# Performance work log

Hardware: AMD Instinct MI355X
Metric: run time of the kernel (lower is better)

Reference implementation:

```python
"""Hybrid decoder trunk: DEPTH layers, each a single pre-RMSNorm mixer sub-layer with three parallel head groups
(MoBA block-sparse attention, NSA native sparse attention, S5 diagonal state-space) that all read the same
normalised input. They are fed by ONE combined input projection and merged by concatenation into ONE output
projection. Each branch output is multiplied by its own SiLU gate path (Mamba-block widening).

Inputs:  x (BATCH, SEQ, D_MODEL) float32 plus per-layer parameters stacked on a leading DEPTH axis.
Output:  (BATCH, SEQ, D_MODEL) residual stream after DEPTH layers.
"""
import math
import jax, jax.numpy as jnp
from jax import lax
import numpy as np

D_MODEL = 2048
BATCH = 4
SEQ = 4096
DEPTH = 2

MIX_WIDTH = D_MODEL
HEAD_DIM = 128
ROPE_DIM = HEAD_DIM // 4
ROPE_THETA = 500000.0
EPS = 1e-6

MOBA_HEADS = 4
MOBA_WIDTH = MOBA_HEADS * HEAD_DIM
MOBA_BLOCK = 256
MOBA_TOPK = 3
MOBA_Q_CHUNK = 32

NSA_HEADS = 4
NSA_WIDTH = NSA_HEADS * HEAD_DIM
NSA_KV_WIDTH = HEAD_DIM
NSA_CMP_LEN = 32
NSA_CMP_STRIDE = 16
NSA_SEL_BLOCK = 64
NSA_SEL_TOPN = 16
NSA_WINDOW = 512
NSA_Q_CHUNK = 64

S5_WIDTH = 1024
S5_GROUP = 16
S5_GROUPS = S5_WIDTH // S5_GROUP
S5_STATE = 64

IN_SPLITS = (MOBA_WIDTH, MOBA_WIDTH, MOBA_WIDTH, MOBA_WIDTH,
             NSA_WIDTH,
             NSA_KV_WIDTH, NSA_KV_WIDTH, NSA_KV_WIDTH, NSA_KV_WIDTH,
             NSA_KV_WIDTH, NSA_KV_WIDTH,
             NSA_HEADS * 3, NSA_WIDTH,
             S5_WIDTH, S5_WIDTH)
IN_WIDTH = 4 * MOBA_WIDTH + 2 * NSA_WIDTH + 6 * NSA_KV_WIDTH + NSA_HEADS * 3 + 2 * S5_WIDTH


def rms_norm(x, w):
    xf = x.astype(jnp.float32)
    y = xf * lax.rsqrt(jnp.mean(xf * xf, axis=-1, keepdims=True) + EPS)
    return (y * w.astype(jnp.float32)).astype(x.dtype)


def rope_tables(pos):
    inv = ROPE_THETA ** (-jnp.arange(0, ROPE_DIM, 2, dtype=jnp.float32) / ROPE_DIM)
    ang = pos.astype(jnp.float32)[:, None] * inv[None, :]
    return jnp.cos(ang), jnp.sin(ang)


def apply_rope(x, cos, sin):
    half = ROPE_DIM // 2
    x1, x2, xp = x[..., :half], x[..., half:ROPE_DIM], x[..., ROPE_DIM:]
    c, s = cos.astype(x.dtype), sin.astype(x.dtype)
    return jnp.concatenate([x1 * c - x2 * s, x2 * c + x1 * s, xp], axis=-1)


def moba_attention(q, k, v):
    """q, k, v: (B, H, S, Dh), QK-normed and rotated. Each query gates fully-past 256-blocks by
    q . mean(k over block), keeps top-min(3, #past) plus its own block (causal), gathers their K/V."""
    b, h, s, dh = q.shape
    nb = -(-s // MOBA_BLOCK)
    pad = nb * MOBA_BLOCK - s
    kp = jnp.pad(k, ((0, 0), (0, 0), (0, pad), (0, 0)))
    vp = jnp.pad(v, ((0, 0), (0, 0), (0, pad), (0, 0)))
    kb = kp.reshape(b, h, nb, MOBA_BLOCK, dh)
    vb = vp.reshape(b, h, nb, MOBA_BLOCK, dh)
    k_mean = jnp.mean(kb.astype(jnp.float32), axis=3)
    topk = min(MOBA_TOPK, nb)
    n_sel = topk * MOBA_BLOCK
    scale = dh ** -0.5
    bi = jnp.arange(b)[:, None, None, None]
    hi = jnp.arange(h)[None, :, None, None]
    blk = jnp.arange(nb)

    def chunk(c):
        start = c * MOBA_Q_CHUNK
        t = start + jnp.arange(MOBA_Q_CHUNK)
        own = start // MOBA_BLOCK
        qc = lax.dynamic_slice_in_dim(q, start, MOBA_Q_CHUNK, axis=2)
        gate = jnp.einsum('bhqd,bhnd->bhqn', qc.astype(jnp.float32), k_mean)
        gate = jnp.where(blk < own, gate, -jnp.inf)
        _, idx = lax.top_k(gate, topk)
        keep = idx < own
        k_sel = kb[bi, hi, idx]
        v_sel = vb[bi, hi, idx]
        s_sel = jnp.einsum('bhqd,bhqnkd->bhqnk', qc, k_sel).astype(jnp.float32) * scale
        s_sel = jnp.where(keep[..., None], s_sel, -jnp.inf).reshape(b, h, MOBA_Q_CHUNK, n_sel)
        k_own = lax.dynamic_slice_in_dim(kp, own * MOBA_BLOCK, MOBA_BLOCK, axis=2)
        v_own = lax.dynamic_slice_in_dim(vp, own * MOBA_BLOCK, MOBA_BLOCK, axis=2)
        s_own = jnp.einsum('bhqd,bhkd->bhqk', qc, k_own).astype(jnp.float32) * scale
        kpos = own * MOBA_BLOCK + jnp.arange(MOBA_BLOCK)
        s_own = jnp.where(kpos[None, :] <= t[:, None], s_own, -jnp.inf)
        p = jax.nn.softmax(jnp.concatenate([s_sel, s_own], axis=-1), axis=-1).astype(v.dtype)
        p_sel = p[..., :n_sel].reshape(b, h, MOBA_Q_CHUNK, topk, MOBA_BLOCK)
        return (jnp.einsum('bhqnk,bhqnkd->bhqd', p_sel, v_sel)
                + jnp.einsum('bhqk,bhkd->bhqd', p[..., n_sel:], v_own))

    out = lax.map(chunk, jnp.arange(s // MOBA_Q_CHUNK))
    return out.transpose(1, 2, 0, 3, 4).reshape(b, h, s, dh)


def nsa_attention(q, kc_tok, vc_tok, ks, vs, kw, vw, gates, kc_norm, pe_k, pe_v,
                  ck_w1, ck_w2, cv_w1, cv_w2):
    """q: (B,H,S,Dh) normed+rotated; kc_tok/vc_tok: (B,S,Dh) raw tokens for compression;
    ks, kw: (B,S,Dh) normed+rotated; vs, vw: (B,S,Dh); gates: (B,H,S,3) sigmoid gates."""
    b, h, s, dh = q.shape
    scale = dh ** -0.5
    t_all = jnp.arange(s)
    n_cmp = (s - NSA_CMP_LEN) // NSA_CMP_STRIDE + 1
    tok = np.arange(n_cmp)[:, None] * NSA_CMP_STRIDE + np.arange(NSA_CMP_LEN)[None, :]
    end = tok[:, -1]

    def compress(x_tok, pe, w1, w2):
        blocks = (x_tok[:, tok] + pe).reshape(b, n_cmp, NSA_CMP_LEN * dh)
        return jax.nn.gelu(blocks @ w1) @ w2

    k_cmp = compress(kc_tok, pe_k, ck_w1, ck_w2)
    v_cmp = compress(vc_tok, pe_v, cv_w1, cv_w2)
    cos_c, sin_c = rope_tables(jnp.asarray(end, jnp.float32))
    k_cmp = apply_rope(rms_norm(k_cmp, kc_norm), cos_c, sin_c)
    valid = jnp.asarray(end)[None, :] <= t_all[:, None]
    s_cmp = jnp.einsum('bhsd,bnd->bhsn', q, k_cmp).astype(jnp.float32) * scale
    p_cmp = jax.nn.softmax(jnp.where(valid, s_cmp, jnp.float32(-1e30)), axis=-1)
    p_cmp = jnp.where(valid, p_cmp, 0.0)
    o_cmp = jnp.einsum('bhsn,bnd->bhsd', p_cmp.astype(v_cmp.dtype), v_cmp)
    n_sel = s // NSA_SEL_BLOCK
    ci = np.arange(n_cmp)[:, None] * NSA_CMP_STRIDE
    sj = np.arange(n_sel)[None, :] * NSA_SEL_BLOCK
    overlap = ((ci < sj + NSA_SEL_BLOCK) & (ci + NSA_CMP_LEN > sj)).astype(np.float32)
    imp = jnp.einsum('bhsn,nj->bsj', p_cmp, jnp.asarray(overlap))
    n_top = min(NSA_SEL_TOPN, n_sel)
    ks_b = ks.reshape(b, n_sel, NSA_SEL_BLOCK, dh)
    vs_b = vs.reshape(b, n_sel, NSA_SEL_BLOCK, dh)
    kw_pad = jnp.pad(kw, ((0, 0), (NSA_WINDOW, 0), (0, 0)))
    vw_pad = jnp.pad(vw, ((0, 0), (NSA_WINDOW, 0), (0, 0)))
    bi = jnp.arange(b)[:, None, None]
    sel_ids = jnp.arange(n_sel)[None, :]

    def chunk(c):
        start = c * NSA_Q_CHUNK
        t = start + jnp.arange(NSA_Q_CHUNK)
        qc = lax.dynamic_slice_in_dim(q, start, NSA_Q_CHUNK, axis=2)
        cur = (t // NSA_SEL_BLOCK)[:, None]
        score = lax.dynamic_slice_in_dim(imp, start, NSA_Q_CHUNK, axis=1)
        score = jnp.where(sel_ids <= cur, score, -jnp.inf)
        forced = (sel_ids == 0) | (sel_ids == cur) | (sel_ids == cur - 1)
        score = jnp.where(forced, jnp.inf, score)
        _, idx = lax.top_k(score, n_top)
        kpos = idx[..., None] * NSA_SEL_BLOCK + jnp.arange(NSA_SEL_BLOCK)
        smask = kpos <= t[None, :, None, None]
        k_g = ks_b[bi, idx]
        v_g = vs_b[bi, idx]
        s_sel = jnp.einsum('bhqd,bqnkd->bhqnk', qc, k_g).astype(jnp.float32) * scale
        s_sel = jnp.where(smask[:, None], s_sel, -jnp.inf).reshape(b, h, NSA_Q_CHUNK, n_top * NSA_SEL_BLOCK)
        p_sel = jax.nn.softmax(s_sel, axis=-1).astype(vs.dtype).reshape(b, h, NSA_Q_CHUNK, n_top, NSA_SEL_BLOCK)
        o_sel = jnp.einsum('bhqnk,bqnkd->bhqd', p_sel, v_g)
        k_win = lax.dynamic_slice_in_dim(kw_pad, start, NSA_WINDOW + NSA_Q_CHUNK, axis=1)
        v_win = lax.dynamic_slice_in_dim(vw_pad, start, NSA_WINDOW + NSA_Q_CHUNK, axis=1)
        wpos = start - NSA_WINDOW + jnp.arange(NSA_WINDOW + NSA_Q_CHUNK)
        wmask = ((wpos[None, :] <= t[:, None]) & (wpos[None, :] > t[:, None] - NSA_WINDOW)
                 & (wpos[None, :] >= 0))
        s_win = jnp.einsum('bhqd,bkd->bhqk', qc, k_win).astype(jnp.float32) * scale
        p_win = jax.nn.softmax(jnp.where(wmask, s_win, -jnp.inf), axis=-1).astype(vw.dtype)
        o_win = jnp.einsum('bhqk,bkd->bhqd', p_win, v_win)
        return o_sel, o_win

    o_sel, o_win = lax.map(chunk, jnp.arange(s // NSA_Q_CHUNK))
    o_sel = o_sel.transpose(1, 2, 0, 3, 4).reshape(b, h, s, dh)
    o_win = o_win.transpose(1, 2, 0, 3, 4).reshape(b, h, s, dh)
    g = gates.astype(q.dtype)
    return g[..., 0:1] * o_cmp + g[..., 1:2] * o_sel + g[..., 2:3] * o_win


def _complex_affine_combine(e1, e2):
    a1r, a1i, b1r, b1i = e1
    a2r, a2i, b2r, b2i = e2
    return (a2r * a1r - a2i * a1i,
            a2r * a1i + a2i * a1r,
            a2r * b1r - a2i * b1i + b2r,
            a2r * b1i + a2i * b1r + b2i)


def s5_ssm(u, a_re, a_im, b_re, b_im, c_re, c_im, d, log_dt):
    """u: (B,S,S5_WIDTH). Per channel group g: x_t = Abar x_{t-1} + Bbar u_t (complex diag, ZOH),
    y_t = Re(C x_t) + D u_t. Returns (B,S,S5_WIDTH)."""
    bsz, s, _ = u.shape
    uf = u.astype(jnp.float32)
    ug = uf.reshape(bsz, s, S5_GROUPS, S5_GROUP)
    dt = jnp.exp(log_dt.astype(jnp.float32))[:, None]
    ar, ai = a_re.astype(jnp.float32), a_im.astype(jnp.float32)
    mag = jnp.exp(dt * ar)
    ang = dt * ai
    abar_r, abar_i = mag * jnp.cos(ang), mag * jnp.sin(ang)
    nr, ni = abar_r - 1.0, abar_i
    den = ar * ar + ai * ai
    fr = (nr * ar + ni * ai) / den
    fi = (ni * ar - nr * ai) / den
    br, bim = b_re.astype(jnp.float32), b_im.astype(jnp.float32)
    bbar_r = fr[..., None] * br - fi[..., None] * bim
    bbar_i = fr[..., None] * bim + fi[..., None] * br
    bu_r = jnp.einsum('bsgc,gpc->sbgp', ug, bbar_r)
    bu_i = jnp.einsum('bsgc,gpc->sbgp', ug, bbar_i)
    a_r = jnp.broadcast_to(abar_r, (s, 1, S5_GROUPS, S5_STATE))
    a_i = jnp.broadcast_to(abar_i, (s, 1, S5_GROUPS, S5_STATE))
    _, _, x_r, x_i = lax.associative_scan(_complex_affine_combine, (a_r, a_i, bu_r, bu_i), axis=0)
    y = (jnp.einsum('sbgp,gcp->bsgc', x_r, c_re.astype(jnp.float32))
         - jnp.einsum('sbgp,gcp->bsgc', x_i, c_im.astype(jnp.float32)))
    y = y.reshape(bsz, s, S5_WIDTH) + d.astype(jnp.float32) * uf
    return y.astype(u.dtype)


def hybrid_layer(x, norm_w, w_in, w_out, moba_q_norm, moba_k_norm, nsa_q_norm, nsa_kc_norm,
                 nsa_ks_norm, nsa_kw_norm, nsa_pe_k, nsa_pe_v, nsa_cmp_k_w1, nsa_cmp_k_w2,
                 nsa_cmp_v_w1, nsa_cmp_v_w2, s5_a_re, s5_a_im, s5_b_re, s5_b_im, s5_c_re, s5_c_im,
                 s5_d, s5_log_dt, s5_glu_w):
    b, s, _ = x.shape
    hdn = rms_norm(x, norm_w)
    proj = hdn @ w_in
    offsets = np.cumsum(IN_SPLITS)[:-1].tolist()
    (mq, mk, mv, mz, nq, nkc, nvc, nks, nvs, nkw, nvw, ng, nz, su, sz) = jnp.split(proj, offsets, axis=-1)
    cos, sin = rope_tables(jnp.arange(s, dtype=jnp.float32))

    def heads(t, n):
        return t.reshape(b, s, n, HEAD_DIM).transpose(0, 2, 1, 3)

    mq = apply_rope(rms_norm(heads(mq, MOBA_HEADS), moba_q_norm), cos, sin)
    mk = apply_rope(rms_norm(heads(mk, MOBA_HEADS), moba_k_norm), cos, sin)
    o_moba = moba_attention(mq, mk, heads(mv, MOBA_HEADS))
    o_moba = o_moba.transpose(0, 2, 1, 3).reshape(b, s, MOBA_WIDTH)
    nq = apply_rope(rms_norm(heads(nq, NSA_HEADS), nsa_q_norm), cos, sin)
    nks = apply_rope(rms_norm(nks, nsa_ks_norm), cos, sin)
    nkw = apply_rope(rms_norm(nkw, nsa_kw_norm), cos, sin)
    gates = jax.nn.sigmoid(ng).reshape(b, s, NSA_HEADS, 3).transpose(0, 2, 1, 3)
    o_nsa = nsa_attention(nq, nkc, nvc, nks, nvs, nkw, nvw, gates, nsa_kc_norm, nsa_pe_k, nsa_pe_v,
                          nsa_cmp_k_w1, nsa_cmp_k_w2, nsa_cmp_v_w1, nsa_cmp_v_w2)
    o_nsa = o_nsa.transpose(0, 2, 1, 3).reshape(b, s, NSA_WIDTH)
    y5 = jax.nn.gelu(s5_ssm(su, s5_a_re, s5_a_im, s5_b_re, s5_b_im, s5_c_re, s5_c_im, s5_d, s5_log_dt))
    o_s5 = y5 * jax.nn.sigmoid(y5 @ s5_glu_w)
    mixed = jnp.concatenate([o_moba * jax.nn.silu(mz), o_nsa * jax.nn.silu(nz), o_s5 * jax.nn.silu(sz)], axis=-1)
    return x + mixed @ w_out


def setup_inputs(seed: int = 0) -> dict:
    key = jax.random.key(seed)
    k = jax.random.split(key, 32)
    f32 = jnp.float32
    L = DEPTH

    def nrm(kk, shape, scale):
        return scale * jax.random.normal(kk, shape, f32)

    n_idx = jnp.arange(S5_STATE, dtype=f32)[None, None, :]
    return {
        "x": jax.random.normal(k[0], (BATCH, SEQ, D_MODEL), f32),
        "norm_w": 1.0 + nrm(k[1], (L, D_MODEL), 0.02),
        "w_in": nrm(k[2], (L, D_MODEL, IN_WIDTH), D_MODEL ** -0.5),
        "w_out": nrm(k[3], (L, MIX_WIDTH, D_MODEL), MIX_WIDTH ** -0.5),
        "moba_q_norm": 1.0 + nrm(k[4], (L, HEAD_DIM), 0.02),
        "moba_k_norm": 1.0 + nrm(k[5], (L, HEAD_DIM), 0.02),
        "nsa_q_norm": 1.0 + nrm(k[6], (L, HEAD_DIM), 0.02),
        "nsa_kc_norm": 1.0 + nrm(k[7], (L, HEAD_DIM), 0.02),
        "nsa_ks_norm": 1.0 + nrm(k[8], (L, HEAD_DIM), 0.02),
        "nsa_kw_norm": 1.0 + nrm(k[9], (L, HEAD_DIM), 0.02),
        "nsa_pe_k": nrm(k[10], (L, NSA_CMP_LEN, HEAD_DIM), 0.1),
        "nsa_pe_v": nrm(k[11], (L, NSA_CMP_LEN, HEAD_DIM), 0.1),
        "nsa_cmp_k_w1": nrm(k[12], (L, NSA_CMP_LEN * HEAD_DIM, HEAD_DIM), (NSA_CMP_LEN * HEAD_DIM) ** -0.5),
        "nsa_cmp_k_w2": nrm(k[13], (L, HEAD_DIM, HEAD_DIM), HEAD_DIM ** -0.5),
        "nsa_cmp_v_w1": nrm(k[14], (L, NSA_CMP_LEN * HEAD_DIM, HEAD_DIM), (NSA_CMP_LEN * HEAD_DIM) ** -0.5),
        "nsa_cmp_v_w2": nrm(k[15], (L, HEAD_DIM, HEAD_DIM), HEAD_DIM ** -0.5),
        "s5_a_re": -0.5 * jnp.exp(nrm(k[16], (L, S5_GROUPS, S5_STATE), 0.01)),
        "s5_a_im": math.pi * n_idx + nrm(k[17], (L, S5_GROUPS, S5_STATE), 0.01),
        "s5_b_re": nrm(k[18], (L, S5_GROUPS, S5_STATE, S5_GROUP), (2 * S5_GROUP) ** -0.5),
        "s5_b_im": nrm(k[19], (L, S5_GROUPS, S5_STATE, S5_GROUP), (2 * S5_GROUP) ** -0.5),
        "s5_c_re": nrm(k[20], (L, S5_GROUPS, S5_GROUP, S5_STATE), S5_STATE ** -0.5),
        "s5_c_im": nrm(k[21], (L, S5_GROUPS, S5_GROUP, S5_STATE), S5_STATE ** -0.5),
        "s5_d": nrm(k[22], (L, S5_WIDTH), 1.0),
        "s5_log_dt": jax.random.uniform(k[23], (L, S5_GROUPS), f32, math.log(0.001), math.log(0.1)),
        "s5_glu_w": nrm(k[24], (L, S5_WIDTH, S5_WIDTH), S5_WIDTH ** -0.5),
    }


def reference(x, norm_w, w_in, w_out, moba_q_norm, moba_k_norm, nsa_q_norm, nsa_kc_norm,
              nsa_ks_norm, nsa_kw_norm, nsa_pe_k, nsa_pe_v, nsa_cmp_k_w1, nsa_cmp_k_w2,
              nsa_cmp_v_w1, nsa_cmp_v_w2, s5_a_re, s5_a_im, s5_b_re, s5_b_im, s5_c_re, s5_c_im,
              s5_d, s5_log_dt, s5_glu_w):
    for l in range(DEPTH):
        x = hybrid_layer(x, norm_w[l], w_in[l], w_out[l], moba_q_norm[l], moba_k_norm[l],
                         nsa_q_norm[l], nsa_kc_norm[l], nsa_ks_norm[l], nsa_kw_norm[l],
                         nsa_pe_k[l], nsa_pe_v[l], nsa_cmp_k_w1[l], nsa_cmp_k_w2[l],
                         nsa_cmp_v_w1[l], nsa_cmp_v_w2[l], s5_a_re[l], s5_a_im[l], s5_b_re[l],
                         s5_b_im[l], s5_c_re[l], s5_c_im[l], s5_d[l], s5_log_dt[l], s5_glu_w[l])
    return x
```

## Files before the change

### kernel.hip

```cpp
#include <hip/hip_runtime.h>
#include <stdint.h>
#include <cstdio>

typedef unsigned short bf16;
typedef short bf16x8 __attribute__((ext_vector_type(8)));
typedef float f32x4 __attribute__((ext_vector_type(4)));
typedef unsigned u32x4 __attribute__((ext_vector_type(4)));
typedef unsigned u32x2 __attribute__((ext_vector_type(2)));
#define LAS __attribute__((address_space(3)))
__device__ __forceinline__ int otid() { int t = threadIdx.x; asm volatile("" : "+v"(t)); return t; }

constexpr int NB = 4, SEQ = 4096, DM = 2048, NT = NB * SEQ, NL = 2;
constexpr int INW = 5900;
constexpr int NP = 5888;
constexpr int O_MQ = 0, O_MK = 512, O_MV = 1024, O_MZ = 1536, O_NQ = 2048, O_KC = 2560, O_VC = 2688, O_KS = 2816, O_VS = 2944,
              O_KW = 3072, O_VW = 3200, O_NZ = 3328, O_SU = 3840, O_SZ = 4864;
constexpr int SRC_NG = 3328;
constexpr int NCMP = 255;
constexpr float EPSN = 1e-6f;
constexpr float SCALE = 0.08838834764831845f;

constexpr size_t MiB = 1u << 20;
constexpr size_t WS_CTL = 0;
constexpr size_t WS_WIN = 1 * MiB;
constexpr size_t WIN_BYTES = (size_t)NP * DM * 2;
constexpr size_t WS_WOUT = WS_WIN + 2 * WIN_BYTES;
constexpr size_t WOUT_BYTES = (size_t)DM * DM * 2;
constexpr size_t WS_GLU = WS_WOUT + 2 * WOUT_BYTES;
constexpr size_t GLU_BYTES = (size_t)1024 * 1024 * 2;
constexpr size_t WS_XB = WS_GLU + 2 * GLU_BYTES;
constexpr size_t WS_PROJ = WS_XB + (size_t)NT * DM * 2;
constexpr size_t WS_MIXED = WS_PROJ + (size_t)NT * NP * 2;
constexpr size_t WS_Y5 = WS_MIXED + (size_t)NT * DM * 2;
constexpr size_t WS_SSQP = WS_Y5 + (size_t)NT * 1024 * 2;
constexpr size_t WS_GATES = WS_SSQP + (size_t)NT * 32 * 4;
constexpr size_t WS_ROPE = WS_GATES + 1 * MiB;
constexpr size_t WS_RS = WS_ROPE + 512 * 1024;
constexpr size_t WS_KMEAN = WS_ROPE + 1 * MiB;
constexpr size_t WS_CMP = WS_KMEAN + 1 * MiB;
constexpr size_t WS_HID = WS_CMP + 1 * MiB;
constexpr size_t WS_CMPB = WS_HID + 1 * MiB;
constexpr size_t WS_ORDER = WS_CMPB + 1 * MiB;
constexpr size_t WS_S5K = WS_ORDER + 1 * MiB;
constexpr size_t WS_S5P1 = WS_S5K + 5 * MiB;
constexpr size_t WS_S5P2 = WS_S5P1 + 32 * MiB;
constexpr size_t WS_S5AL = WS_S5P2 + 32 * MiB;
constexpr size_t WS_W1F = WS_S5AL + 1 * MiB;
constexpr size_t WS_CST = WS_W1F + 4 * MiB;
constexpr size_t WS_WGF = WS_CST + 1 * MiB;
constexpr size_t WS_W2F = WS_WGF + 1 * MiB;
constexpr size_t WS_END = WS_W2F + 1 * MiB;
static_assert(WS_END <= 536870912ull, "workspace map exceeds 512 MiB");
constexpr size_t SUG_OFF = (size_t)256 * 256 * 128;

__device__ const double INVF[16] = {1.0, 0.44036660267178046, 0.19392274474868576, 0.08539710028576561, 0.03760603093086393,
    0.016560440080994446, 0.007292664737217109, 0.003211445994752591, 0.001414213562373095, 0.000622772421914596,
    0.0002742481756762073, 0.00012076973741146504, 5.318295896944988e-05, 2.341999896140934e-05, 1.031338537721246e-05,
    4.5416704806078695e-06};

__device__ __forceinline__ void dsincos(double a, double& s, double& c) {
    const double k = rint(a * 0.63661977236758134308);
    double r = fma(-k, 1.57079632679489655800e+00, a);
    r = fma(-k, 6.12323399573676603587e-17, r);
    const double r2 = r * r;
    double sp = 1.0 / 6227020800.0;
    sp = fma(sp, r2, -1.0 / 39916800.0); sp = fma(sp, r2, 1.0 / 362880.0); sp = fma(sp, r2, -1.0 / 5040.0);
    sp = fma(sp, r2, 1.0 / 120.0); sp = fma(sp, r2, -1.0 / 6.0); sp = fma(sp, r2, 1.0);
    const double sn = sp * r;
    double cp = -1.0 / 87178291200.0;
    cp = fma(cp, r2, 1.0 / 479001600.0); cp = fma(cp, r2, -1.0 / 3628800.0); cp = fma(cp, r2, 1.0 / 40320.0);
    cp = fma(cp, r2, -1.0 / 720.0); cp = fma(cp, r2, 1.0 / 24.0); cp = fma(cp, r2, -0.5); cp = fma(cp, r2, 1.0);
    const long long q = (long long)k & 3;
    if (q == 0) { s = sn; c = cp; } else if (q == 1) { s = cp; c = -sn; } else if (q == 2) { s = -sn; c = -cp; } else { s = -cp; c = sn; }
}
__device__ __forceinline__ float wave_sum(float v) {
#pragma unroll
    for (int o = 1; o < 64; o <<= 1) v += __shfl_xor(v, o);
    return v;
}
__device__ __forceinline__ float wave_max(float v) {
#pragma unroll
    for (int o = 1; o < 64; o <<= 1) v = fmaxf(v, __shfl_xor(v, o));
    return v;
}
__device__ __forceinline__ float sigmoidf_(float x) { return __builtin_amdgcn_rcpf(1.0f + __builtin_amdgcn_exp2f(-1.4426950408889634f * x)); }
__device__ __forceinline__ float siluf_(float x) { return x * sigmoidf_(x); }
__device__ __forceinline__ float geluf_(float x) { return x * sigmoidf_(1.5957691216057308f * (x + 0.044715f * x * x * x)); }
__device__ __forceinline__ float bf2f(bf16 b) { return __uint_as_float((unsigned)b << 16); }
__device__ __forceinline__ unsigned f2bf(float f) { const unsigned u = __float_as_uint(f); return (u + 0x7fffu + ((u >> 16) & 1u)) >> 16; }
__device__ __forceinline__ unsigned pk2(float lo, float hi) { return f2bf(lo) | (f2bf(hi) << 16); }
__device__ __forceinline__ float2 ld2(const bf16* p, int lane) { const unsigned w = ((const unsigned*)p)[lane]; return make_float2(__uint_as_float(w << 16), __uint_as_float(w & 0xffff0000u)); }

namespace pg8 {
constexpr int BM = 256, BK = 64, HALF = 128, HTB = HALF * BK * 2, STAGE_BYTES = 8 * HTB, NXCD = 8, WGM = 8;
__host__ __device__ __forceinline__ int lds_byte(int r, int c) { const int st = (r >> 4) * 2 + (c >> 5), rr = r & 15, cc = c & 31, ob = rr * 64 + cc * 2; return st * 1024 + (ob ^ (((ob >> 9) & 1) << 5)); }
__host__ __device__ __forceinline__ void stage_rc(int b, int& R, int& C) { const int st = b / 1024, sb = b % 1024, swz = sb ^ (((sb >> 9) & 1) << 5); R = (st >> 1) * 16 + swz / 64; C = (st & 1) * 32 + (swz % 64) / 2; }
__host__ __device__ __forceinline__ int perm32(int rho) { const int n = rho >> 4, i = rho & 15; return 8 * (i >> 2) + 4 * n + (i & 3); }
struct Unit { int pm, pn; };
struct Gemm { const bf16* A; const bf16* Bt; int M, N, K, lda; };
struct StaticOrder {
    int nM, nN, nwg, G, c, permN;
    __host__ __device__ void init(int M, int N, int G_, int c_, int permN_ = 0) { nM = M / BM; nN = N / BM; nwg = nM * nN; G = G_; c = c_; permN = permN_; }
    __host__ __device__ bool next(int i, Unit& u) const {
        const long L = (long)i * G + c; if (L >= nwg) return false;
        int wgid = (int)L; { const int q = nwg / NXCD, r = nwg % NXCD, xcd = wgid % NXCD, off = wgid / NXCD; wgid = (xcd < r ? xcd * (q + 1) : r * (q + 1) + (xcd - r) * q) + off; }
        const int nig = WGM * nN, gid = wgid / nig, fm = gid * WGM, gsz = (nM - fm) < WGM ? (nM - fm) : WGM;
        u.pm = fm + ((wgid % nig) % gsz); u.pn = (wgid % nig) / gsz;
        if (permN) u.pn = (int)((u.pn < 12 ? (0x14dc50c9a403169ull >> (5 * u.pn)) : (0x5a2a456071d1e6ull >> (5 * (u.pn - 12)))) & 31ull);
        return true;
    }
};
__device__ __forceinline__ unsigned cvt_pk_bf16(float lo, float hi) { unsigned r; asm volatile("v_cvt_pk_bf16_f32 %0, %1, %2" : "=v"(r) : "v"(lo), "v"(hi)); return r; }

template <class Epi, class Sched>
__device__ __forceinline__ void gemm_phase(LAS unsigned char* lds, const Gemm g, const Sched& S, const Epi& E) {
    constexpr bool ALIGN_EPI = true;
    const int tid = otid(), wid = __builtin_amdgcn_readfirstlane(tid >> 6), lane = tid & 63, wr = wid >> 2, wc = wid & 3, fr = lane & 15, fq = lane >> 4;
    const int K = g.K, nt = K / BK;
    unsigned voffA[2], voffB[2];
#pragma unroll
    for (int i = 0; i < 2; ++i) { int R, C; stage_rc(tid * 16 + i * 8192, R, C); const int Rb = Epi::PERM ? ((R & ~31) + perm32(R & 31)) : R;
        voffA[i] = (unsigned)(R * g.lda + C) * 2u; voffB[i] = (unsigned)(Rb * K + C) * 2u; }
    const size_t kstep = (size_t)(BK * 2);
    const size_t hstepA = (size_t)HALF * g.lda * 2, hstepB = (size_t)HALF * K * 2;
    const size_t tstepA = 2 * hstepA, tstepB = 2 * hstepB;
    const unsigned ldsw = (unsigned)wid * 1024u;
    const int aoff = lds_byte(wr * 64 + fr, fq * 8), boff = lds_byte(wc * 32 + fr, fq * 8);
#define PG8_SA(b, h) (((b) * 2 + (h)) * HTB)
#define PG8_SB(b, h) ((4 + (b) * 2 + (h)) * HTB)
#define PG8_STAGE(bufoff, gbase, voff) do { _Pragma("unroll") for (int _i = 0; _i < 2; ++_i) \
        __builtin_amdgcn_global_load_lds((const unsigned*)((const char*)(gbase) + (voff)[_i]), (LAS unsigned*)(lds + (bufoff) + ldsw + _i * 8192), 16, 0, 0); } while (0)
#define PG8_LDA(dst, b, h) do { _Pragma("unroll") for (int m = 0; m < 4; ++m) _Pragma("unroll") for (int k = 0; k < 2; ++k) dst[m][k] = *(const LAS bf16x8*)(lds + PG8_SA(b, h) + aoff + m * 2048 + k * 1024); } while (0)
#define PG8_LDB(dst, b, h) do { _Pragma("unroll") for (int n = 0; n < 2; ++n) _Pragma("unroll") for (int k = 0; k < 2; ++k) dst[n][k] = *(const LAS bf16x8*)(lds + PG8_SB(b, h) + boff + n * 2048 + k * 1024); } while (0)
#define PG8_MMA(ai, bj, At, Bt) do { __builtin_amdgcn_s_setprio(1); _Pragma("unroll") for (int m = 0; m < 4; ++m) _Pragma("unroll") for (int n = 0; n < 2; ++n) _Pragma("unroll") for (int k = 0; k < 2; ++k) \
        acc[ai][bj][m][n] = __builtin_amdgcn_mfma_f32_16x16x32_bf16(Bt[n][k], At[m][k], acc[ai][bj][m][n], 0, 0, 0); __builtin_amdgcn_s_setprio(0); } while (0)
#define PG8_WAIT_V(n) asm volatile("s_waitcnt vmcnt(" #n ")" ::: "memory")
#define PG8_WAIT_L(n) asm volatile("s_waitcnt lgkmcnt(" #n ")" ::: "memory")
#define PG8_BAR __builtin_amdgcn_s_barrier()
#define PG8_SCHED __builtin_amdgcn_sched_barrier(0)
    Unit cur, nxt; int ui = 0;
    if (!S.next(0, cur)) return;
    typename Epi::Pre pre = E.pre(cur, wr), pren = pre;
    f32x4 acc[2][2][4][2];
#pragma unroll
    for (int a = 0; a < 2; ++a)
#pragma unroll
        for (int b = 0; b < 2; ++b)
#pragma unroll
            for (int m = 0; m < 4; ++m)
#pragma unroll
                for (int n = 0; n < 2; ++n) acc[a][b][m][n] = (f32x4){0.f, 0.f, 0.f, 0.f};
    bf16x8 At[4][2], B0[2][2], B1[2][2];
    const char* cA = (const char*)g.A + (size_t)cur.pm * tstepA; const char* cB = (const char*)g.Bt + (size_t)cur.pn * tstepB;
    PG8_STAGE(PG8_SB(0, 0), cB, voffB); PG8_STAGE(PG8_SB(0, 1), cB + hstepB, voffB); PG8_STAGE(PG8_SA(0, 0), cA, voffA); PG8_STAGE(PG8_SA(0, 1), cA + hstepA, voffA);
    if (wr == 1) PG8_BAR;
    PG8_WAIT_V(2); PG8_BAR;
    PG8_STAGE(PG8_SB(1, 0), cB + kstep, voffB); PG8_STAGE(PG8_SA(1, 0), cA + kstep, voffA); PG8_STAGE(PG8_SB(1, 1), cB + hstepB + kstep, voffB);
    PG8_WAIT_V(6); PG8_BAR;
    for (;;) {
        const bool has_next = S.next(ui + 1, nxt);
        const char* nA = has_next ? (const char*)g.A + (size_t)nxt.pm * tstepA : cA; const char* nB = has_next ? (const char*)g.Bt + (size_t)nxt.pn * tstepB : cB;
        for (int t = 0; t < nt; t += 2) {
            const bool last = (t == nt - 2);
            const char* a1 = cA + (size_t)(t + 1) * kstep;
            const char* a2 = last ? nA : cA + (size_t)(t + 2) * kstep; const char* b2 = last ? nB : cB + (size_t)(t + 2) * kstep;
            const char* a3 = a2 + kstep; const char* b3 = b2 + kstep;
            PG8_LDB(B0, 0, 0); PG8_LDB(B1, 0, 1); PG8_SCHED; PG8_LDA(At, 0, 0); PG8_STAGE(PG8_SA(1, 1), a1 + hstepA, voffA);
            PG8_WAIT_V(8); PG8_WAIT_L(0); PG8_BAR; PG8_MMA(0, 0, At, B0); PG8_MMA(0, 1, At, B1); PG8_BAR; PG8_SCHED;
            PG8_LDA(At, 0, 1); PG8_STAGE(PG8_SB(0, 0), b2, voffB); PG8_STAGE(PG8_SB(0, 1), b2 + hstepB, voffB); PG8_STAGE(PG8_SA(0, 0), a2, voffA);
            PG8_WAIT_V(8); PG8_WAIT_L(0); PG8_BAR; PG8_MMA(1, 0, At, B0); PG8_MMA(1, 1, At, B1); PG8_BAR; PG8_SCHED;
            PG8_LDB(B0, 1, 0); PG8_LDB(B1, 1, 1); PG8_SCHED; PG8_LDA(At, 1, 0); PG8_STAGE(PG8_SA(0, 1), a2 + hstepA, voffA);
            PG8_WAIT_V(8); PG8_WAIT_L(0); PG8_BAR; PG8_MMA(0, 0, At, B0); PG8_MMA(0, 1, At, B1); PG8_BAR; PG8_SCHED;
            PG8_LDA(At, 1, 1); PG8_STAGE(PG8_SB(1, 0), b3, voffB); PG8_STAGE(PG8_SB(1, 1), b3 + hstepB, voffB); PG8_STAGE(PG8_SA(1, 0), a3, voffA);
            PG8_WAIT_V(8); PG8_WAIT_L(0); PG8_BAR; PG8_MMA(1, 0, At, B0); PG8_MMA(1, 1, At, B1); PG8_BAR; PG8_SCHED;
        }
        if constexpr (ALIGN_EPI) { if (wr == 0) PG8_BAR; }
        if (has_next) pren = E.pre(nxt, wr);
        E(acc, cur, wr, wc, fr, fq, pre);
        if (!has_next) break;
        pre = pren;
#pragma unroll
        for (int a = 0; a < 2; ++a)
#pragma unroll
            for (int b = 0; b < 2; ++b)
#pragma unroll
                for (int m = 0; m < 4; ++m)
#pragma unroll
                    for (int n = 0; n < 2; ++n) acc[a][b][m][n] = (f32x4){0.f, 0.f, 0.f, 0.f};
        cur = nxt; cA = nA; cB = nB; ++ui;
        if constexpr (ALIGN_EPI) { if (wr == 1) PG8_BAR; }
    }
    PG8_WAIT_V(0);
    if constexpr (!ALIGN_EPI) { if (wr == 0) PG8_BAR; }
    PG8_BAR;
#undef PG8_SA
#undef PG8_SB
#undef PG8_STAGE
#undef PG8_LDA
#undef PG8_LDB
#undef PG8_MMA
#undef PG8_WAIT_V
#undef PG8_WAIT_L
#undef PG8_BAR
#undef PG8_SCHED
}
}

struct EpiProj {
    static constexpr bool PERM = true;
    bf16* O; bf16* ug; const float* rs; const float *nw0, *nw1, *nw2, *nw3, *nw4; const float2* cs; float* kmean; LAS unsigned char* xl;
    struct Pre { float r0, r1; };
    __device__ __forceinline__ Pre pre(const pg8::Unit& u, int wr) const { const float* p = rs + u.pm * 256 + 64 * wr + (otid() & 63); Pre q; q.r0 = p[0]; q.r1 = p[128]; return q; }
    __device__ __forceinline__ static int nid(int h) { return h < 4 ? 0 : h < 8 ? 1 : (h >= 16 && h < 20) ? 2 : h == 22 ? 3 : h == 24 ? 4 : -1; }
    __device__ __forceinline__ void operator()(const f32x4 (&acc)[2][2][4][2], const pg8::Unit& u, int wr, int wc, int fr, int fq, const Pre& pr) const {
        const float rsv[2] = {pr.r0, pr.r1};
        const int row0 = u.pm * 256 + wr * 64 + fr, col0 = u.pn * 256 + wc * 32 + 8 * fq;
        const int n0 = nid(2 * u.pn), n1 = nid(2 * u.pn + 1);
        if (n0 < 0 && n1 < 0) {
            const bool su = (u.pn >= O_SU / 256) && (u.pn < O_SZ / 256);
            const int cs0 = col0 - O_SU;
#pragma unroll
            for (int ai = 0; ai < 2; ++ai)
#pragma unroll
                for (int m = 0; m < 4; ++m) {
                    const float r = __shfl(rsv[ai], m * 16 + fr);
                    const int row = row0 + ai * 128 + m * 16;
                    bf16* rowp = su ? ug + (((size_t)((row >> 12) * 64 + (cs0 >> 4)) * SEQ + (row & (SEQ - 1))) * 16 + (cs0 & 8)) : O + (size_t)row * NP + col0;
                    const size_t bjs = su ? (size_t)8 * SEQ * 16 : (size_t)128;
#pragma unroll
                    for (int bj = 0; bj < 2; ++bj) { const f32x4 v0 = acc[ai][bj][m][0] * r, v1 = acc[ai][bj][m][1] * r;
                        u32x4 w; w.x = pg8::cvt_pk_bf16(v0[0], v0[1]); w.y = pg8::cvt_pk_bf16(v0[2], v0[3]); w.z = pg8::cvt_pk_bf16(v1[0], v1[1]); w.w = pg8::cvt_pk_bf16(v1[2], v1[3]);
                        *(u32x4*)(rowp + bj * bjs) = w; }
                }
            return;
        }
        LAS float* part = (LAS float*)xl;
        LAS float* ksum = (LAS float*)(xl + 8192);
#pragma unroll
        for (int ai = 0; ai < 2; ++ai)
#pragma unroll
            for (int m = 0; m < 4; ++m) {
                const float r = __shfl(rsv[ai], m * 16 + fr);
#pragma unroll
                for (int bj = 0; bj < 2; ++bj) { const f32x4 v0 = acc[ai][bj][m][0] * r, v1 = acc[ai][bj][m][1] * r;
                    float ss = (v0[0] * v0[0] + v0[1] * v0[1]) + (v0[2] * v0[2] + v0[3] * v0[3]) + (v1[0] * v1[0] + v1[1] * v1[1]) + (v1[2] * v1[2] + v1[3] * v1[3]);
                    ss += __shfl_xor(ss, 16); ss += __shfl_xor(ss, 32);
                    if (fq == 0) part[((ai * 128 + wr * 64 + m * 16 + fr) * 2 + bj) * 4 + wc] = ss; }
            }
        asm volatile("s_waitcnt lgkmcnt(0)" ::: "memory"); __builtin_amdgcn_s_barrier(); asm volatile("" ::: "memory");
        float csum[2][8];
#pragma unroll
        for (int bj = 0; bj < 2; ++bj)
#pragma unroll
            for (int e = 0; e < 8; ++e) csum[bj][e] = 0.f;
        f32x4 wq[2][2];
#pragma unroll
        for (int bj = 0; bj < 2; ++bj) { const int ni = bj ? n1 : n0;
            const float* wp = (ni <= 0 ? nw0 : ni == 1 ? nw1 : ni == 2 ? nw2 : ni == 3 ? nw3 : nw4) + wc * 32 + 8 * fq;
            wq[bj][0] = *(const f32x4*)wp; wq[bj][1] = *(const f32x4*)(wp + 4); }
        f32x4 cnx[4];
        const int ol = otid() & 63, ofr = ol & 15, ofq1 = (ol >> 4) & 1;
        { const f32x4* c4 = (const f32x4*)(cs + (size_t)((u.pm * 256 + wr * 64 + ofr) & (SEQ - 1)) * 16 + 8 * ofq1);
#pragma unroll
          for (int q = 0; q < 4; ++q) cnx[q] = c4[q]; }
#pragma unroll
        for (int ai = 0; ai < 2; ++ai)
#pragma unroll
            for (int m = 0; m < 4; ++m) {
                const float r = __shfl(rsv[ai], m * 16 + fr);
                const int rl = ai * 128 + wr * 64 + m * 16 + fr;
                bf16* rowp = O + (size_t)(u.pm * 256 + rl) * NP + col0;
                f32x4 ccur[4];
#pragma unroll
                for (int q = 0; q < 4; ++q) ccur[q] = cnx[q];
                if (ai * 4 + m < 7) { const int rn_ = (ai * 4 + m + 1 >= 4 ? 128 : 0) + wr * 64 + ((ai * 4 + m + 1) & 3) * 16 + ofr;
                    const f32x4* c4 = (const f32x4*)(cs + (size_t)((u.pm * 256 + rn_) & (SEQ - 1)) * 16 + 8 * ofq1);
#pragma unroll
                    for (int q = 0; q < 4; ++q) cnx[q] = c4[q]; }
#pragma unroll
                for (int bj = 0; bj < 2; ++bj) {
                    const int ni = bj ? n1 : n0;
                    float v[8];
#pragma unroll
                    for (int e = 0; e < 8; ++e) v[e] = ((e < 4) ? acc[ai][bj][m][0][e & 3] : acc[ai][bj][m][1][e & 3]) * r;
                    if (ni >= 0) {
                        const f32x4 p4 = *(const LAS f32x4*)(part + (rl * 2 + bj) * 4);
                        const float rn = 1.0f / sqrtf(((p4[0] + p4[1]) + (p4[2] + p4[3])) * (1.0f / 128.0f) + EPSN);
#pragma unroll
                        for (int e = 0; e < 8; ++e) v[e] *= rn * ((e < 4) ? wq[bj][0][e & 3] : wq[bj][1][e & 3]);
                        if (wc == 0) {
#pragma unroll
                            for (int e = 0; e < 8; ++e) { const float other = __shfl_xor(v[e], 32); const float cx = ccur[e >> 1][2 * (e & 1)], cy = ccur[e >> 1][2 * (e & 1) + 1];
                                v[e] = (fq < 2) ? (v[e] * cx - other * cy) : (v[e] * cx + other * cy); }
                        }
                        if (ni == 1) {
#pragma unroll
                            for (int e = 0; e < 8; ++e) csum[bj][e] += v[e];
                        }
                    }
                    u32x4 w; w.x = pg8::cvt_pk_bf16(v[0], v[1]); w.y = pg8::cvt_pk_bf16(v[2], v[3]); w.z = pg8::cvt_pk_bf16(v[4], v[5]); w.w = pg8::cvt_pk_bf16(v[6], v[7]);
                    *(u32x4*)(rowp + bj * 128) = w;
                }
                asm volatile("" ::: "memory");
            }
        if (n0 == 1) {
#pragma unroll
            for (int bj = 0; bj < 2; ++bj)
#pragma unroll
                for (int e = 0; e < 8; ++e) { float s = csum[bj][e]; s += __shfl_xor(s, 1); s += __shfl_xor(s, 2); s += __shfl_xor(s, 4); s += __shfl_xor(s, 8);
                    if (fr == 0) ksum[wr * 256 + bj * 128 + wc * 32 + 8 * fq + e] = s; }
            asm volatile("s_waitcnt lgkmcnt(0)" ::: "memory"); __builtin_amdgcn_s_barrier(); asm volatile("" ::: "memory");
            const int tid = otid();
            if (tid < 256) { const int h = 2 * u.pn + (tid >> 7) - 4, b = u.pm >> 4, n = u.pm & 15;
                kmean[((size_t)(b * 4 + h) * 16 + n) * 128 + (tid & 127)] = (ksum[tid] + ksum[256 + tid]) * (1.0f / 256.0f); }
        }
    }
};
struct EpiGlu {
    static constexpr bool PERM = true;
    bf16* mixed; const bf16* y5; const bf16* proj;
    struct Pre {};
    __device__ __forceinline__ Pre pre(const pg8::Unit&, int) const { return Pre{}; }
    __device__ __forceinline__ void operator()(const f32x4 (&acc)[2][2][4][2], const pg8::Unit& u, int wr, int wc, int fr, int fq, const Pre&) const {
        const int row0 = u.pm * 256 + wr * 64 + fr, col0 = u.pn * 256 + wc * 32 + 8 * fq;
#pragma unroll
        for (int ai = 0; ai < 2; ++ai) {
            u32x4 yv[4][2], zv[4][2];
#pragma unroll
            for (int m = 0; m < 4; ++m)
#pragma unroll
                for (int bj = 0; bj < 2; ++bj) { const size_t row = (size_t)(row0 + ai * 128 + m * 16); const int col = col0 + bj * 128;
                    yv[m][bj] = *(const u32x4*)(y5 + row * 1024 + col); zv[m][bj] = *(const u32x4*)(proj + row * NP + O_SZ + col); }
            asm volatile("" ::: "memory");
#pragma unroll
            for (int m = 0; m < 4; ++m) {
                const size_t row = (size_t)(row0 + ai * 128 + m * 16);
#pragma unroll
                for (int bj = 0; bj < 2; ++bj) {
                    const int col = col0 + bj * 128;
                    float o[8];
#pragma unroll
                    for (int e = 0; e < 8; ++e) {
                        const float a = (e < 4) ? acc[ai][bj][m][0][e & 3] : acc[ai][bj][m][1][e & 3];
                        const unsigned yw = yv[m][bj][e >> 1], zw = zv[m][bj][e >> 1];
                        const float y = (e & 1) ? __uint_as_float(yw & 0xffff0000u) : __uint_as_float(yw << 16);
                        const float z = (e & 1) ? __uint_as_float(zw & 0xffff0000u) : __uint_as_float(zw << 16);
                        o[e] = y * sigmoidf_(a) * siluf_(z);
                    }
                    u32x4 w; w.x = pg8::cvt_pk_bf16(o[0], o[1]); w.y = pg8::cvt_pk_bf16(o[2], o[3]); w.z = pg8::cvt_pk_bf16(o[4], o[5]); w.w = pg8::cvt_pk_bf16(o[6], o[7]);
                    *(u32x4*)(mixed + row * DM + 1024 + col) = w;
                }
            }
        }
    }
};
struct EpiOut {
    static constexpr bool PERM = true;
    float* out; bf16* xb; float* ssqp; int last; float* rs; unsigned* cnt; LAS unsigned* fl;
    struct Pre {};
    __device__ __forceinline__ Pre pre(const pg8::Unit&, int) const { return Pre{}; }
    __device__ __forceinline__ void operator()(const f32x4 (&acc)[2][2][4][2], const pg8::Unit& u, int wr, int wc, int fr, int fq, const Pre&) const {
        const int row0 = u.pm * 256 + wr * 64 + fr, col0 = u.pn * 256 + wc * 32 + 8 * fq;
#pragma unroll
        for (int ai = 0; ai < 2; ++ai) {
            u32x4 xv[4][2];
#pragma unroll
            for (int m = 0; m < 4; ++m)
#pragma unroll
                for (int bj = 0; bj < 2; ++bj) xv[m][bj] = *(const u32x4*)(xb + (size_t)(row0 + ai * 128 + m * 16) * DM + col0 + bj * 128);
            asm volatile("" ::: "memory");
#pragma unroll
            for (int m = 0; m < 4; ++m) {
                const size_t row = (size_t)(row0 + ai * 128 + m * 16);
                float ss = 0.f;
#pragma unroll
                for (int bj = 0; bj < 2; ++bj) {
                    const size_t off = row * DM + col0 + bj * 128;
                    const u32x4 xw = xv[m][bj];
                    f32x4 a, b;
                    a[0] = __uint_as_float(xw.x << 16) + acc[ai][bj][m][0][0]; a[1] = __uint_as_float(xw.x & 0xffff0000u) + acc[ai][bj][m][0][1];
                    a[2] = __uint_as_float(xw.y << 16) + acc[ai][bj][m][0][2]; a[3] = __uint_as_float(xw.y & 0xffff0000u) + acc[ai][bj][m][0][3];
                    b[0] = __uint_as_float(xw.z << 16) + acc[ai][bj][m][1][0]; b[1] = __uint_as_float(xw.z & 0xffff0000u) + acc[ai][bj][m][1][1];
                    b[2] = __uint_as_float(xw.w << 16) + acc[ai][bj][m][1][2]; b[3] = __uint_as_float(xw.w & 0xffff0000u) + acc[ai][bj][m][1][3];
                    if (last) { *(f32x4*)(out + off) = a; *(f32x4*)(out + off + 4) = b; }
                    else {
                        ss += ((a[0] * a[0] + a[1] * a[1]) + (a[2] * a[2] + a[3] * a[3])) + ((b[0] * b[0] + b[1] * b[1]) + (b[2] * b[2] + b[3] * b[3]));
                        u32x4 w; w.x = pg8::cvt_pk_bf16(a[0], a[1]); w.y = pg8::cvt_pk_bf16(a[2], a[3]); w.z = pg8::cvt_pk_bf16(b[0], b[1]); w.w = pg8::cvt_pk_bf16(b[2], b[3]);
                        *(u32x4*)(xb + off) = w;
                    }
                }
                if (!last) {
                    ss += __shfl_xor(ss, 16); ss += __shfl_xor(ss, 32);
                    if (fq == 0) __hip_atomic_store((unsigned*)(ssqp + row * 32 + u.pn * 4 + wc), __float_as_uint(ss), __ATOMIC_RELAXED, __HIP_MEMORY_SCOPE_AGENT);
                }
            }
        }
        if (!last) {
            const int tid = otid();
            asm volatile("s_waitcnt vmcnt(0)" ::: "memory"); __builtin_amdgcn_s_barrier();
            if (tid == 0) {
                const unsigned old = __hip_atomic_fetch_add(cnt + u.pm, 1u, __ATOMIC_RELAXED, __HIP_MEMORY_SCOPE_AGENT);
                if (old == 7u) { __builtin_amdgcn_fence(__ATOMIC_ACQUIRE, "agent"); asm volatile("s_waitcnt vmcnt(0)" ::: "memory"); }
                fl[0] = old; }
            asm volatile("s_waitcnt lgkmcnt(0)" ::: "memory"); __builtin_amdgcn_s_barrier(); asm volatile("" ::: "memory");
            if (fl[0] == 7u) { asm volatile("; last arriver" ::: "memory");
                if (tid < 256) { const f32x4* sp = (const f32x4*)(ssqp + (size_t)(u.pm * 256 + tid) * 32); float s = 0.f;
#pragma unroll
                    for (int i = 0; i < 8; ++i) { const f32x4 v = sp[i]; s += (v[0] + v[1]) + (v[2] + v[3]); }
                    rs[u.pm * 256 + tid] = 1.0f / sqrtf(s * (1.0f / DM) + EPSN); }
            }
        }
    }
};

struct Params {
    const float* in[25];
    float* out;
    unsigned char* ws;
    int ph_lo, ph_hi;
};
constexpr int LDS_BYTES = 147456;
constexpr int NWAVES = 8;

namespace a1 { __device__ __forceinline__ void prep_w1(const Params& P, LAS unsigned char* lds); }
namespace s5 { __device__ __forceinline__ void tables_task(const Params& P, LAS unsigned char* lds, const int l, const int g, const int part); }
__device__ __forceinline__ void p0_transpose_item(const float* W, int ldsrc, int srccol0, int K, const float* kscale, bf16* WT, int n0, int k0, LAS float* scr, int lane) {
    float tv[32];
#pragma unroll
    for (int i = 0; i < 32; ++i) tv[i] = W[(size_t)(k0 + 2 * i + (lane >> 5)) * ldsrc + srccol0 + (lane & 31)];
#pragma unroll
    for (int i = 0; i < 32; ++i) { const int kk = 2 * i + (lane >> 5); float v = tv[i]; if (kscale) v *= kscale[k0 + kk]; scr[kk * 33 + (lane & 31)] = v; }
    asm volatile("s_waitcnt lgkmcnt(0)" ::: "memory");
    const int c = lane & 7;
#pragma unroll
    for (int j = 0; j < 4; ++j) { const int n = (lane >> 3) + 8 * j; const LAS float* s = scr + (8 * c) * 33 + n;
        u32x4 o; o.x = pk2(s[0 * 33], s[1 * 33]); o.y = pk2(s[2 * 33], s[3 * 33]); o.z = pk2(s[4 * 33], s[5 * 33]); o.w = pk2(s[6 * 33], s[7 * 33]);
        *(u32x4*)(WT + (size_t)(n0 + n) * K + k0 + 8 * c) = o; }
    asm volatile("s_waitcnt lgkmcnt(0)" ::: "memory");
}
__device__ __forceinline__ void phase_prep(const Params& P, LAS unsigned char* lds) {
    const int tid = otid(), lane = tid & 63, wave = tid >> 6;
    LAS float* scr = (LAS float*)(lds + wave * 16384);
    const int gw = blockIdx.x * NWAVES + wave, NGW = gridDim.x * NWAVES;
    constexpr int I_IN = (DM / 64) * (NP / 32), I_OUT = (DM / 64) * (DM / 32), I_GLU = (1024 / 64) * (1024 / 32);
    constexpr int PER_L = I_IN + I_OUT + I_GLU;
    for (int pass = 0; pass < 2; ++pass) {
    if ((pass == 0) == ((blockIdx.x & 1) == 0)) {
    for (int it = gw; it < NL * PER_L; it += NGW) {
        const int l = it / PER_L; int r = it % PER_L;
        if (r < I_IN) { const int nb = r % (NP / 32), kb = r / (NP / 32), n0 = nb * 32, src = n0 + (n0 >= SRC_NG ? 12 : 0);
            p0_transpose_item(P.in[2] + (size_t)l * DM * INW, INW, src, DM, P.in[1] + l * DM, (bf16*)(P.ws + WS_WIN + l * WIN_BYTES), n0, kb * 64, scr, lane); continue; }
        r -= I_IN;
        if (r < I_OUT) { const int nb = r % (DM / 32), kb = r / (DM / 32);
            p0_transpose_item(P.in[3] + (size_t)l * DM * DM, DM, nb * 32, DM, nullptr, (bf16*)(P.ws + WS_WOUT + l * WOUT_BYTES), nb * 32, kb * 64, scr, lane); continue; }
        r -= I_OUT;
        { const int nb = r % 32, kb = r / 32;
            p0_transpose_item(P.in[24] + (size_t)l * 1024 * 1024, 1024, nb * 32, 1024, nullptr, (bf16*)(P.ws + WS_GLU + l * GLU_BYTES), nb * 32, kb * 64, scr, lane); }
    }
    const float* x = P.in[0]; bf16* xb = (bf16*)(P.ws + WS_XB); float* rs = (float*)(P.ws + WS_RS);
    for (int m = gw; m < NT; m += NGW) {
        const f32x4* xr = (const f32x4*)(x + (size_t)m * DM) + lane;
        u32x2* o8 = (u32x2*)(xb + (size_t)m * DM) + lane;
        float s = 0.f;
        f32x4 xv[8];
#pragma unroll
        for (int j = 0; j < 8; ++j) xv[j] = xr[64 * j];
        __builtin_amdgcn_sched_barrier(0);
#pragma unroll
        for (int j = 0; j < 8; ++j) { const f32x4 v = xv[j]; s += (v[0] * v[0] + v[1] * v[1]) + (v[2] * v[2] + v[3] * v[3]); u32x2 w; w.x = pk2(v[0], v[1]); w.y = pk2(v[2], v[3]); o8[64 * j] = w; }
        __builtin_amdgcn_sched_barrier(0);
        s = wave_sum(s);
        if (lane == 0) rs[m] = 1.0f / sqrtf(s * (1.0f / DM) + EPSN);
    }
    float2* cs = (float2*)(P.ws + WS_ROPE);
    for (int i = blockIdx.x * blockDim.x + tid; i < SEQ * 16; i += gridDim.x * blockDim.x) {
        double s, c; dsincos((double)(i >> 4) * INVF[i & 15], s, c); cs[i] = make_float2((float)c, (float)s);
    }
    } else {
        for (int t = blockIdx.x; t < NL * 64 * 4; t += gridDim.x) s5::tables_task(P, lds, t >> 8, (t >> 2) & 63, t & 3);
    }
    __syncthreads();
    }
    a1::prep_w1(P, lds);
    if (blockIdx.x == 0) {
        int* order = (int*)(P.ws + WS_ORDER);
        const int u = tid; const int cu = (u < 256) ? (2 * (u & 63) + 46) : (8 * ((u - 256) & 15) + 9);
        int rank = 0;
        for (int v = 0; v < 512; ++v) { const int cv = (v < 256) ? (2 * (v & 63) + 46) : (8 * ((v - 256) & 15) + 9); rank += (cv > cu || (cv == cu && v < u)) ? 1 : 0; }
        order[rank] = u;
    }
}

__device__ __forceinline__ void phase_gemm1(const Params& P, LAS unsigned char* lds, int l) {
    pg8::Gemm g{(const bf16*)(P.ws + WS_XB), (const bf16*)(P.ws + WS_WIN + l * WIN_BYTES), NT, NP, DM, DM};
    pg8::StaticOrder S; S.init(NT, NP, gridDim.x, blockIdx.x, 1);
    EpiProj E{(bf16*)(P.ws + WS_PROJ), (bf16*)(P.out + SUG_OFF), (const float*)(P.ws + WS_RS), P.in[4] + l * 128, P.in[5] + l * 128, P.in[6] + l * 128, P.in[8] + l * 128, P.in[9] + l * 128,
              (const float2*)(P.ws + WS_ROPE), (float*)(P.ws + WS_KMEAN), lds + 131072};
    pg8::gemm_phase<EpiProj, pg8::StaticOrder>(lds, g, S, E);
}
__device__ __forceinline__ void phase_out(const Params& P, LAS unsigned char* lds, int l) {
    pg8::Gemm g{(const bf16*)(P.ws + WS_MIXED), (const bf16*)(P.ws + WS_WOUT + l * WOUT_BYTES), NT, DM, DM, DM};
    pg8::StaticOrder S; S.init(NT, DM, gridDim.x, blockIdx.x);
    EpiOut E{P.out, (bf16*)(P.ws + WS_XB), (float*)(P.ws + WS_SSQP), l == NL - 1 ? 1 : 0, (float*)(P.ws + WS_RS), (unsigned*)(P.ws + WS_CTL) + 2048 + 64 * l, (LAS unsigned*)(lds + 131072 + 12288)};
    pg8::gemm_phase<EpiOut, pg8::StaticOrder>(lds, g, S, E);
}

namespace att {
typedef short s16x4 __attribute__((ext_vector_type(4)));
typedef float f32x16 __attribute__((ext_vector_type(16)));
constexpr int SHM_K = 16384, SHM_V = 16384;
constexpr int OFF_V = 0, OFF_K = 2 * SHM_V, OFF_WS = 2 * SHM_V + 2 * SHM_K;
constexpr int OFF_X = OFF_WS + 8 * 256;
constexpr unsigned WINF = 0x7fffffffu;
constexpr float THR = 8.f;
#define KSWZ(row, colB) ((row) * 256 + ((colB) ^ (((row) & 7) << 4)))
#define SBAR() __builtin_amdgcn_sched_barrier(0)
#define LDSBAR() do { asm volatile("s_waitcnt lgkmcnt(0)" ::: "memory"); __builtin_amdgcn_s_barrier(); asm volatile("" ::: "memory"); } while (0)
__device__ __forceinline__ int v_st(int k, int c) { const int kk = (k & ~0xC) | ((k & 4) << 1) | ((k & 8) >> 1); return ((kk >> 3) * 4 + (c >> 5)) * 512 + ((kk & 7) * 32 + (c & 31)) * 2; }
__device__ __forceinline__ int v_rd_base(int lane) { return ((lane & 3) << 3) | (((lane >> 2) & 3) << 6) | (((lane >> 4) & 1) << 5) | (((lane >> 5) & 1) << 8); }
constexpr int v_rd_off(int d0, int ks, int half) { return d0 * 512 + ks * 4096 + half * 2048; }
__device__ __forceinline__ int crow(int r, int hi) { return (r & 3) + 8 * (r >> 2) + 4 * hi; }
__device__ __forceinline__ unsigned cvtpk(float lo, float hi) { unsigned r; asm volatile("v_cvt_pk_bf16_f32 %0, %1, %2" : "=v"(r) : "v"(lo), "v"(hi)); return r; }

__device__ __forceinline__ void mask_tile(f32x16& p0, f32x16& p1, int dq, unsigned W) {
    const float NEG = -__builtin_inff();
#pragma unroll
    for (int r = 0; r < 16; ++r) {
        const int c = (r & 3) + 8 * (r >> 2);
        if ((unsigned)(dq - c) >= W) p0[r] = NEG;
        if ((unsigned)(dq - c - 32) >= W) p1[r] = NEG;
    }
}
__device__ __forceinline__ void qkt(f32x16& p0, f32x16& p1, LAS const unsigned char* Kb, int r32, int hi, const bf16x8* qr) {
    p0 = f32x16{}; p1 = f32x16{};
    const int ka0 = (int)(uintptr_t)(Kb + KSWZ(r32, (0 * 16 + hi * 8) * 2)), ka1 = (int)(uintptr_t)(Kb + KSWZ(r32, (1 * 16 + hi * 8) * 2));
    const int ka2 = (int)(uintptr_t)(Kb + KSWZ(r32, (2 * 16 + hi * 8) * 2)), ka3 = (int)(uintptr_t)(Kb + KSWZ(r32, (3 * 16 + hi * 8) * 2));
#define Q_KR(dst, addr, off) asm volatile("ds_read_b128 %0, %1 offset:%2" : "=&v"(dst) : "v"(addr), "i"(off) : "memory")
#define Q_KRD(F, kaa, kab, hoff) do { Q_KR(F[0], kaa, hoff); Q_KR(F[1], kaa, hoff + 8192); Q_KR(F[2], kab, hoff); Q_KR(F[3], kab, hoff + 8192); } while (0)
#define Q_WAIT() do { asm volatile("s_waitcnt lgkmcnt(0)" ::: "memory"); SBAR(); } while (0)
#define Q_QK(F, q0) do { \
        p0 = __builtin_amdgcn_mfma_f32_32x32x16_bf16(F[0], qr[q0], p0, 0, 0, 0); p1 = __builtin_amdgcn_mfma_f32_32x32x16_bf16(F[1], qr[q0], p1, 0, 0, 0); \
        p0 = __builtin_amdgcn_mfma_f32_32x32x16_bf16(F[2], qr[q0 + 1], p0, 0, 0, 0); p1 = __builtin_amdgcn_mfma_f32_32x32x16_bf16(F[3], qr[q0 + 1], p1, 0, 0, 0); } while (0)
    bf16x8 FA[4], FB[4];
    Q_KRD(FA, ka0, ka1, 0); Q_WAIT();
    Q_KRD(FB, ka2, ka3, 0); Q_QK(FA, 0); Q_WAIT();
    Q_KRD(FA, ka0, ka1, 128); Q_QK(FB, 2); Q_WAIT();
    Q_KRD(FB, ka2, ka3, 128); Q_QK(FA, 4); Q_WAIT();
    Q_QK(FB, 6);
#undef Q_KR
#undef Q_KRD
#undef Q_WAIT
#undef Q_QK
}
__device__ __forceinline__ void pv_tile(f32x16* o, int vb, bf16x8 pa0, bf16x8 pa1, bf16x8 pa2, bf16x8 pa3) {
#define TRRD(dst, off) asm volatile("ds_read_b64_tr_b16 %0, %1 offset:%2" : "=&v"(dst) : "v"(vb), "i"(off) : "memory")
#define PV_D0(d0) do { s16x4 l0, l1, l2, l3, h0, h1, h2, h3; constexpr int b_ = v_rd_off(d0, 0, 0); \
        TRRD(l0, b_); TRRD(h0, b_ + 2048); TRRD(l1, b_ + 4096); TRRD(h1, b_ + 6144); TRRD(l2, b_ + 8192); TRRD(h2, b_ + 10240); TRRD(l3, b_ + 12288); TRRD(h3, b_ + 14336); \
        asm volatile("s_waitcnt lgkmcnt(0)" ::: "memory"); SBAR(); \
        o[d0] = __builtin_amdgcn_mfma_f32_32x32x16_bf16(pa0, (bf16x8){l0[0], l0[1], l0[2], l0[3], h0[0], h0[1], h0[2], h0[3]}, o[d0], 0, 0, 0); \
        o[d0] = __builtin_amdgcn_mfma_f32_32x32x16_bf16(pa1, (bf16x8){l1[0], l1[1], l1[2], l1[3], h1[0], h1[1], h1[2], h1[3]}, o[d0], 0, 0, 0); \
        o[d0] = __builtin_amdgcn_mfma_f32_32x32x16_bf16(pa2, (bf16x8){l2[0], l2[1], l2[2], l2[3], h2[0], h2[1], h2[2], h2[3]}, o[d0], 0, 0, 0); \
        o[d0] = __builtin_amdgcn_mfma_f32_32x32x16_bf16(pa3, (bf16x8){l3[0], l3[1], l3[2], l3[3], h3[0], h3[1], h3[2], h3[3]}, o[d0], 0, 0, 0); } while (0)
    PV_D0(0); PV_D0(1); PV_D0(2); PV_D0(3);
#undef PV_D0
#undef TRRD
}

template <bool IMP>
__device__ __forceinline__ void attn_tiles(LAS unsigned char* lds, const bf16x8 (&qr)[8], const bf16* Kp, const bf16* Vp, const int kvs,
                                           unsigned long long tilemask, const int pos, const int wlo, const int whi, const unsigned W,
                                           const unsigned long long rowmask, const int shift,
                                           f32x16 (&o)[4], float& m_reg, float& l_reg, float (&imp)[32]) {
    const int tid = otid(), wid = __builtin_amdgcn_readfirstlane(tid >> 6), lane = tid & 63, r32 = lane & 31, hi = lane >> 5;
    LAS unsigned char* V_lds = lds + OFF_V; LAS unsigned char* K_lds = lds + OFF_K;
    LAS float* al_l = (LAS float*)(lds + OFF_WS) + wid * 64 + 32;
    const int sr = tid >> 4, sc = (tid & 15) * 8;
    const int vst0 = v_st(sr, sc), vst1 = v_st(32 + sr, sc), kws = KSWZ(sr, sc * 2);
    const int vb0 = (int)(uintptr_t)V_lds + v_rd_base(lane);
    const int qm = pos - 4 * hi;
    constexpr float C2 = 1.4426950408889634f * SCALE;
    bf16x8 st_k0, st_k1, st_v0, st_v1;
#define A_LOAD(j_) do { const size_t r0_ = (size_t)((j_) * 64 + sr) * kvs + sc, r1_ = r0_ + (size_t)32 * kvs; \
        st_v0 = *(const bf16x8*)(Vp + r0_); st_v1 = *(const bf16x8*)(Vp + r1_); st_k0 = *(const bf16x8*)(Kp + r0_); st_k1 = *(const bf16x8*)(Kp + r1_); } while (0)
#define A_WRITE(bf_) do { *(LAS bf16x8*)(K_lds + (bf_) * SHM_K + kws) = st_k0; *(LAS bf16x8*)(K_lds + (bf_) * SHM_K + kws + 32 * 256) = st_k1; \
        *(LAS bf16x8*)(V_lds + (bf_) * SHM_V + vst0) = st_v0; *(LAS bf16x8*)(V_lds + (bf_) * SHM_V + vst1) = st_v1; } while (0)
    if (tilemask == 0ull) return;
    int j = __ffsll((long long)tilemask) - 1; tilemask &= tilemask - 1;
    A_LOAD(j); A_WRITE(0);
    LDSBAR();
    int jn = -1;
    if (tilemask) { jn = __ffsll((long long)tilemask) - 1; tilemask &= tilemask - 1; A_LOAD(jn); }
    int buf = 0; float carry = 0.f;
    for (;;) {
        const int kb = j * 64;
        const bool act = (kb <= whi) && ((long long)kb + 63 + (long long)W > (long long)wlo);
        if (act) {
            f32x16 p0, p1;
            SBAR(); qkt(p0, p1, K_lds + buf * SHM_K, r32, hi, qr); SBAR();
            const bool needm = (kb + 63 > wlo) || ((long long)kb + (long long)W <= (long long)whi);
            if (needm) { asm volatile("; boundary tile" ::: "memory"); mask_tile(p0, p1, qm - kb, W); }
            const bool rowsel = ((rowmask >> (kb >> shift)) & 1ull) != 0ull;
            if (!__all(rowsel)) { asm volatile("; row-select mask" ::: "memory"); const float NEG = -__builtin_inff();
#pragma unroll
                for (int r = 0; r < 16; ++r) { p0[r] = rowsel ? p0[r] : NEG; p1[r] = rowsel ? p1[r] : NEG; } }
            float pmax;
            { float m0 = fmaxf(fmaxf(p0[0], p0[1]), p0[2]), m1 = fmaxf(fmaxf(p0[3], p0[4]), p0[5]), m2 = fmaxf(fmaxf(p0[6], p0[7]), p0[8]), m3 = fmaxf(fmaxf(p0[9], p0[10]), p0[11]);
              float m4 = fmaxf(fmaxf(p0[12], p0[13]), p0[14]), m5 = fmaxf(fmaxf(p0[15], p1[0]), p1[1]), m6 = fmaxf(fmaxf(p1[2], p1[3]), p1[4]), m7 = fmaxf(fmaxf(p1[5], p1[6]), p1[7]);
              float m8 = fmaxf(fmaxf(p1[8], p1[9]), p1[10]), m9 = fmaxf(fmaxf(p1[11], p1[12]), p1[13]), ma = fmaxf(p1[14], p1[15]);
              m0 = fmaxf(fmaxf(m0, m1), m2); m3 = fmaxf(fmaxf(m3, m4), m5); m6 = fmaxf(fmaxf(m6, m7), m8); m9 = fmaxf(m9, ma);
              pmax = fmaxf(fmaxf(m0, m3), fmaxf(m6, m9)); }
            { auto rr = __builtin_amdgcn_permlane32_swap(__float_as_uint(pmax), __float_as_uint(pmax), false, false);
              pmax = fmaxf(__uint_as_float(rr[0]), __uint_as_float(rr[1])); }
            float mn, alpha;
            if (__all((pmax - m_reg) * SCALE <= THR)) { mn = m_reg; alpha = 1.f; }
            else { mn = fmaxf(m_reg, pmax); alpha = __builtin_amdgcn_exp2f((m_reg - mn) * C2); m_reg = mn; }
            const float mnL = -mn * C2;
#pragma unroll
            for (int r = 0; r < 16; ++r) { p0[r] = __builtin_amdgcn_exp2f(fmaf(p0[r], C2, mnL)); p1[r] = __builtin_amdgcn_exp2f(fmaf(p1[r], C2, mnL)); }
            float ps;
            { float s0 = (p0[0] + p0[1]) + (p0[2] + p0[3]), s1 = (p0[4] + p0[5]) + (p0[6] + p0[7]), s2 = (p0[8] + p0[9]) + (p0[10] + p0[11]), s3 = (p0[12] + p0[13]) + (p0[14] + p0[15]);
              float s4 = (p1[0] + p1[1]) + (p1[2] + p1[3]), s5_ = (p1[4] + p1[5]) + (p1[6] + p1[7]), s6 = (p1[8] + p1[9]) + (p1[10] + p1[11]), s7 = (p1[12] + p1[13]) + (p1[14] + p1[15]);
              ps = ((s0 + s1) + (s2 + s3)) + ((s4 + s5_) + (s6 + s7)); }
            { auto rr = __builtin_amdgcn_permlane32_swap(__float_as_uint(ps), __float_as_uint(ps), false, false);
              ps = __uint_as_float(rr[0]) + __uint_as_float(rr[1]); }
            l_reg = l_reg * alpha + ps;
            if (__any(alpha < 1.f)) {
                asm volatile("; rescale" ::: "memory");
                if (hi == 0) al_l[r32] = alpha;
                asm volatile("s_waitcnt lgkmcnt(0)" ::: "memory");
#pragma unroll
                for (int r = 0; r < 16; ++r) { const float a = al_l[crow(r, hi)];
#pragma unroll
                    for (int d_ = 0; d_ < 4; ++d_) o[d_][r] *= a; }
            }
            if constexpr (IMP) {
                float e3[4], f3[4], s0[4], s1[4];
#pragma unroll
                for (int q = 0; q < 4; ++q) { e3[q] = __shfl_xor(p0[4 * q + 3], 32); f3[q] = __shfl_xor(p1[4 * q + 3], 32);
                    s0[q] = (p0[4 * q] + p0[4 * q + 1]) + (p0[4 * q + 2] + p0[4 * q + 3]); s1[q] = (p1[4 * q] + p1[4 * q + 1]) + (p1[4 * q + 2] + p1[4 * q + 3]); }
                carry *= alpha;
#pragma unroll
                for (int q = 0; q < 4; ++q) {
                    s0[q] += hi ? e3[q] : (q > 0 ? e3[q > 0 ? q - 1 : 0] : carry);
                    s1[q] += hi ? f3[q] : (q > 0 ? f3[q > 0 ? q - 1 : 0] : e3[3]);
                }
                carry = f3[3];
#pragma unroll
                for (int i = 0; i < 32; ++i) imp[i] *= alpha;
#pragma unroll
                for (int tt = 0; tt < 4; ++tt) if (j == tt) {
#pragma unroll
                    for (int q = 0; q < 4; ++q) { imp[(tt * 2 + 0) * 4 + q] += s0[q]; imp[(tt * 2 + 1) * 4 + q] += s1[q]; } }
            }
            bf16x8 pa0, pa1, pa2, pa3;
#define PK4(P_, B_, OUT) do { const unsigned a0 = cvtpk(P_[B_ + 0], P_[B_ + 1]), a1 = cvtpk(P_[B_ + 2], P_[B_ + 3]); \
        const unsigned b0 = cvtpk(P_[B_ + 4], P_[B_ + 5]), b1 = cvtpk(P_[B_ + 6], P_[B_ + 7]); \
        auto r0 = __builtin_amdgcn_permlane32_swap(a0, b0, false, false); auto r1 = __builtin_amdgcn_permlane32_swap(a1, b1, false, false); \
        u32x4 w = {r0[0], r1[0], r0[1], r1[1]}; OUT = *reinterpret_cast<bf16x8*>(&w); } while (0)
            PK4(p0, 0, pa0); PK4(p0, 8, pa1); PK4(p1, 0, pa2); PK4(p1, 8, pa3);
#undef PK4
            SBAR();
            pv_tile(o, vb0 + buf * SHM_V, pa0, pa1, pa2, pa3);
        } else if (IMP) carry = 0.f;
        if (jn < 0) break;
        A_WRITE(buf ^ 1);
        LDSBAR();
        j = jn; buf ^= 1;
        if (tilemask) { jn = __ffsll((long long)tilemask) - 1; tilemask &= tilemask - 1; A_LOAD(jn); } else jn = -1;
    }
    LDSBAR();
#undef A_LOAD
#undef A_WRITE
}

template <int BR>
__device__ __forceinline__ void nsa_epi(const f32x16 (&o)[4], const float il, LAS float* li_l, float* accb, const float* gt, int r32, int hi, bf16* mixed, const bf16* zb) {
    asm volatile("" : "+v"(r32), "+v"(hi));
    if (hi == 0) li_l[r32] = il;
    asm volatile("s_waitcnt lgkmcnt(0)" ::: "memory");
#pragma unroll
    for (int rh = 0; rh < 2; ++rh) {
        float sv[8], av[8][4], zv[8][4];
#pragma unroll
        for (int q = 0; q < 8; ++q) { const int r = rh * 8 + q, rw = crow(r, hi);
            sv[q] = li_l[rw] * gt[rw * 12 + BR];
#pragma unroll
            for (int d0 = 0; d0 < 4; ++d0) { const int col = d0 * 32 + r32;
                if (BR >= 1) av[q][d0] = accb[rw * 128 + col];
                if (BR == 2) zv[q][d0] = bf2f(zb[(size_t)rw * NP + col]); } }
#pragma unroll
        for (int q = 0; q < 8; ++q) { const int r = rh * 8 + q, rw = crow(r, hi);
#pragma unroll
            for (int d0 = 0; d0 < 4; ++d0) { const int col = d0 * 32 + r32;
                if (BR == 0) accb[rw * 128 + col] = o[d0][r] * sv[q];
                else if (BR == 1) accb[rw * 128 + col] = av[q][d0] + o[d0][r] * sv[q];
                else { const float v = (av[q][d0] + o[d0][r] * sv[q]) * siluf_(zv[q][d0]);
                    const float vn = __shfl_xor(v, 1);
                    if ((r32 & 1) == 0) *(unsigned*)(mixed + (size_t)rw * DM + col) = cvtpk(v, vn); } } }
        asm volatile("" ::: "memory");
    }
}

__device__ __forceinline__ void nsa_unit(const Params& P, LAS unsigned char* lds, const int b, const int c) {
    const int tid = otid(), wid = __builtin_amdgcn_readfirstlane(tid >> 6), lane = tid & 63, r32 = lane & 31, hi = lane >> 5;
    const int head = wid >> 1, half = wid & 1;
    const int t_base = c * 64, trow = t_base + half * 32, pos = trow + r32;
    const bf16* proj = (const bf16*)(P.ws + WS_PROJ);
    const bf16* pb = proj + (size_t)b * SEQ * NP;
    const bf16* prow = pb + (size_t)pos * NP;
    bf16x8 qr[8];
#pragma unroll
    for (int d0 = 0; d0 < 8; ++d0) qr[d0] = *(const bf16x8*)(prow + O_NQ + head * 128 + d0 * 16 + hi * 8);
    LAS float* li_l = (LAS float*)(lds + OFF_WS) + wid * 64;
    float* accb = P.out + ((size_t)blockIdx.x * 256 + wid * 32) * 128;
    const float* gt = (const float*)(P.ws + WS_GATES) + (size_t)(b * SEQ + trow) * 12 + head * 3;
    const bf16* cmpk = (const bf16*)(P.ws + WS_CMPB) + (size_t)(0 * NB + b) * 256 * 128;
    const bf16* cmpv = (const bf16*)(P.ws + WS_CMPB) + (size_t)(1 * NB + b) * 256 * 128;
    f32x16 o[4]; float m_reg, l_reg;
    float dummy[32];
    {
        float imp[32];
#pragma unroll
        for (int i = 0; i < 32; ++i) imp[i] = 0.f;
#pragma unroll
        for (int d = 0; d < 4; ++d) o[d] = f32x16{};
        m_reg = -1e30f; l_reg = 0.f;
        const int posc = (pos - 31) >> 4, wloc = (trow - 31) >> 4, whic = trow >> 4;
        const int maxc = (t_base + 32) >> 4;
        const int ntile = (maxc >> 6) + 1;
        attn_tiles<true>(lds, qr, cmpk, cmpv, 128, (1ull << ntile) - 1ull, posc, wloc, whic, WINF, ~0ull, 12, o, m_reg, l_reg, imp);
        const float il = l_reg > 0.f ? 1.f / l_reg : 0.f;
        nsa_epi<0>(o, il, li_l, accb, gt, r32, hi, nullptr, nullptr);
        LAS float* impH = (LAS float*)lds;
        LAS float* ih = impH + ((head * 64 + half * 32 + r32) * 64);
#pragma unroll
        for (int tt = 0; tt < 4; ++tt)
#pragma unroll
            for (int hh = 0; hh < 2; ++hh)
#pragma unroll
                for (int q = 0; q < 4; ++q) ih[tt * 16 + hh * 8 + 2 * q + hi] = imp[(tt * 2 + hh) * 4 + q] * il;
    }
    LDSBAR();
    LAS float* score = (LAS float*)(lds + OFF_X);
    LAS unsigned char* selb = lds + OFF_X + 64 * 65 * 4;
    LAS unsigned* un = (LAS unsigned*)(lds + OFF_X + 64 * 65 * 4 + 512);
    {
        const int row = tid >> 3, part = tid & 7;
        const LAS float* impH = (const LAS float*)lds;
#pragma unroll
        for (int e = 0; e < 8; ++e) { const int jj = part * 8 + e;
            float s = (impH[(0 * 64 + row) * 64 + jj] + impH[(1 * 64 + row) * 64 + jj]) + (impH[(2 * 64 + row) * 64 + jj] + impH[(3 * 64 + row) * 64 + jj]);
            if (jj > c) s = -__builtin_inff();
            if (jj == 0 || jj == c || jj == c - 1) s = __builtin_inff();
            score[row * 65 + jj] = s; }
        if (tid < 2) un[tid] = 0u;
        LDSBAR();
        float sv[64];
#pragma unroll
        for (int j2 = 0; j2 < 64; ++j2) sv[j2] = score[row * 65 + j2];
        unsigned byte = 0u;
#pragma unroll
        for (int e = 0; e < 8; ++e) { const int jj = part * 8 + e; const float sj = score[row * 65 + jj]; int rank = 0;
#pragma unroll
            for (int j2 = 0; j2 < 64; ++j2) rank += (sv[j2] > sj || (sv[j2] == sj && j2 < jj)) ? 1 : 0;
            if (rank < 16 && jj <= c) byte |= 1u << e; }
        selb[row * 8 + part] = (unsigned char)byte;
        __hip_atomic_fetch_or(&un[part >> 2], byte << (8 * (part & 3)), __ATOMIC_RELAXED, __HIP_MEMORY_SCOPE_WORKGROUP);
    }
    LDSBAR();
    const unsigned long long rowmask = *(const LAS unsigned long long*)(selb + (half * 32 + r32) * 8);
    const unsigned long long selt = (unsigned long long)un[0] | ((unsigned long long)un[1] << 32);
    {
#pragma unroll
        for (int d = 0; d < 4; ++d) o[d] = f32x16{};
        m_reg = -1e30f; l_reg = 0.f;
        attn_tiles<false>(lds, qr, pb + O_KS, pb + O_VS, NP, selt, pos, trow, trow + 31, WINF, rowmask, 6, o, m_reg, l_reg, dummy);
        nsa_epi<1>(o, 1.f / l_reg, li_l, accb, gt, r32, hi, nullptr, nullptr);
    }
    {
#pragma unroll
        for (int d = 0; d < 4; ++d) o[d] = f32x16{};
        m_reg = -1e30f; l_reg = 0.f;
        const int lo = c > 8 ? c - 8 : 0;
        const unsigned long long upto = (c == 63) ? ~0ull : ((1ull << (c + 1)) - 1ull);
        const unsigned long long wt = upto & ~((1ull << lo) - 1ull);
        attn_tiles<false>(lds, qr, pb + O_KW, pb + O_VW, NP, wt, pos, trow, trow + 31, 512u, ~0ull, 12, o, m_reg, l_reg, dummy);
        bf16* mixed = (bf16*)(P.ws + WS_MIXED) + (size_t)(b * SEQ + trow) * DM + 512 + head * 128;
        const bf16* zb = pb + (size_t)trow * NP + O_NZ + head * 128;
        nsa_epi<2>(o, 1.f / l_reg, li_l, accb, gt, r32, hi, mixed, zb);
    }
}

__device__ __forceinline__ void moba_unit(const Params& P, LAS unsigned char* lds, const int b, const int h, const int own) {
    const int tid = otid(), wid = __builtin_amdgcn_readfirstlane(tid >> 6), lane = tid & 63, r32 = lane & 31, hi = lane >> 5;
    const int trow = own * 256 + wid * 32, pos = trow + r32;
    const bf16* proj = (const bf16*)(P.ws + WS_PROJ);
    const bf16* pb = proj + (size_t)b * SEQ * NP;
    const bf16* prow = pb + (size_t)pos * NP;
    bf16x8 qr[8];
#pragma unroll
    for (int d0 = 0; d0 < 8; ++d0) qr[d0] = *(const bf16x8*)(prow + O_MQ + h * 128 + d0 * 16 + hi * 8);
    LAS float* li_l = (LAS float*)(lds + OFF_WS) + wid * 64;
    LAS float* kml = (LAS float*)(lds + OFF_X);
    LAS unsigned* un = (LAS unsigned*)(lds + OFF_X + 8192);
    {
        const f32x4* src = (const f32x4*)((const float*)(P.ws + WS_KMEAN) + (size_t)(b * 4 + h) * 16 * 128);
        ((LAS f32x4*)kml)[tid] = src[tid];
        if (tid == 0) un[0] = 0u;
    }
    LDSBAR();
    float g[15];
#pragma unroll
    for (int n = 0; n < 15; ++n) g[n] = 0.f;
#pragma unroll
    for (int d0 = 0; d0 < 8; ++d0) {
        float qf[8];
#pragma unroll
        for (int e = 0; e < 8; ++e) qf[e] = bf2f((bf16)qr[d0][e]);
#pragma unroll
        for (int n = 0; n < 15; ++n) if (n < own) {
            const f32x4 k0 = *(const LAS f32x4*)(kml + n * 128 + d0 * 16 + hi * 8), k1 = *(const LAS f32x4*)(kml + n * 128 + d0 * 16 + hi * 8 + 4);
            g[n] += (qf[0] * k0[0] + qf[1] * k0[1]) + (qf[2] * k0[2] + qf[3] * k0[3]) + (qf[4] * k1[0] + qf[5] * k1[1]) + (qf[6] * k1[2] + qf[7] * k1[3]);
        }
    }
#pragma unroll
    for (int n = 0; n < 15; ++n) { g[n] += __shfl_xor(g[n], 32); if (n >= own) g[n] = -__builtin_inff(); }
    unsigned sel = 1u << own;
#pragma unroll
    for (int n = 0; n < 15; ++n) { int rank = 0;
#pragma unroll
        for (int n2 = 0; n2 < 15; ++n2) rank += (g[n2] > g[n] || (g[n2] == g[n] && n2 < n)) ? 1 : 0;
        if (n < own && rank < 3) sel |= 1u << n; }
    __hip_atomic_fetch_or(&un[0], sel, __ATOMIC_RELAXED, __HIP_MEMORY_SCOPE_WORKGROUP);
    LDSBAR();
    const unsigned blocks = un[0];
    unsigned long long tmask = 0ull;
#pragma unroll
    for (int n = 0; n < 16; ++n) if ((blocks >> n) & 1u) tmask |= 0xFull << (4 * n);
    f32x16 o[4]; float m_reg = -1e30f, l_reg = 0.f; float dummy[32];
#pragma unroll
    for (int d = 0; d < 4; ++d) o[d] = f32x16{};
    attn_tiles<false>(lds, qr, pb + O_MK + h * 128, pb + O_MV + h * 128, NP, tmask, pos, trow, trow + 31, WINF, (unsigned long long)sel, 8, o, m_reg, l_reg, dummy);
    const float il = 1.f / l_reg;
    if (hi == 0) li_l[r32] = il;
    asm volatile("s_waitcnt lgkmcnt(0)" ::: "memory");
    bf16* mixed = (bf16*)(P.ws + WS_MIXED) + (size_t)(b * SEQ + trow) * DM + h * 128;
    const bf16* zb = pb + (size_t)trow * NP + O_MZ + h * 128;
#pragma unroll
    for (int rh = 0; rh < 2; ++rh) {
        float zv[8][4];
#pragma unroll
        for (int q = 0; q < 8; ++q) { const int rw = crow(rh * 8 + q, hi);
#pragma unroll
            for (int d0 = 0; d0 < 4; ++d0) zv[q][d0] = bf2f(zb[(size_t)rw * NP + d0 * 32 + r32]); }
#pragma unroll
        for (int q = 0; q < 8; ++q) { const int r = rh * 8 + q, rw = crow(r, hi); const float s = li_l[rw];
#pragma unroll
            for (int d0 = 0; d0 < 4; ++d0) { const int col = d0 * 32 + r32;
                const float v = o[d0][r] * s * siluf_(zv[q][d0]);
                const float vn = __shfl_xor(v, 1);
                if ((r32 & 1) == 0) *(unsigned*)(mixed + (size_t)rw * DM + col) = cvtpk(v, vn); } }
        asm volatile("" ::: "memory");
    }
}
#undef KSWZ
#undef SBAR
#undef LDSBAR
}

namespace s5 {
typedef float f32x16 __attribute__((ext_vector_type(16)));
typedef float f32x2 __attribute__((ext_vector_type(2)));
constexpr int KT_ELEMS = 65 * 256, KT_BYTES = KT_ELEMS * 2, PF_ELEMS = 131072;
constexpr int UCOL = 2064, XCOL = 272, SROW = 129;
constexpr int L_U = 0, L_KT = 32 * UCOL, L_S = L_KT + KT_BYTES, L_XB = L_S + 32 * SROW * 4, L_CARRY = L_XB + 32 * XCOL, L_END = L_CARRY + 512;
static_assert(L_END <= 147456 && (L_KT % 16) == 0 && (L_S % 16) == 0 && (L_XB % 16) == 0, "s5 lds map");

__device__ __forceinline__ void tables_task(const Params& P, LAS unsigned char* lds, const int l, const int g, const int part) {
    const int tid = otid();
    LAS f32x2* pw = (LAS f32x2*)lds;
    LAS f32x2* fz = (LAS f32x2*)(lds + 65 * 64 * 8);
    __syncthreads();
    if (tid < 64) {
        const int p = tid;
        const double dt = exp((double)P.in[23][l * 64 + g]);
        const double ar = P.in[16][l * 4096 + g * 64 + p], ai = P.in[17][l * 4096 + g * 64 + p];
        const double mag = exp(dt * ar);
        double sn, cs; dsincos(dt * ai, sn, cs);
        const double abr = mag * cs, abi = mag * sn;
        const double nr = abr - 1.0, ni = abi, den = ar * ar + ai * ai;
        fz[p] = (f32x2){(float)((nr * ar + ni * ai) / den), (float)((ni * ar - nr * ai) / den)};
        double pr = 1.0, pi = 0.0;
        for (int n = 0; n <= 64; ++n) { pw[n * 64 + p] = (f32x2){(float)pr, (float)pi}; const double t = pr * abr - pi * abi; pi = pr * abi + pi * abr; pr = t; }
        if (part == 0) ((f32x2*)(P.ws + WS_S5AL))[(l * 64 + g) * 64 + p] = pw[64 * 64 + p];
    }
    __syncthreads();
    LAS float* bre = (LAS float*)(lds + 65 * 64 * 8 + 512);
    LAS float* bim = bre + 1024;
    LAS float* cre = bim + 1024;
    LAS float* cim = cre + 1024;
    { const float* gb = P.in[18] + (size_t)l * 65536 + g * 1024; const float* gbi = P.in[19] + (size_t)l * 65536 + g * 1024;
      const float* gc = P.in[20] + (size_t)l * 65536 + g * 1024; const float* gci = P.in[21] + (size_t)l * 65536 + g * 1024;
      for (int i = tid; i < 1024; i += 512) { bre[i] = gb[i]; bim[i] = gbi[i]; cre[i] = gc[i]; cim[i] = gci[i]; } }
    __syncthreads();
    bf16* P1 = (bf16*)(P.ws + WS_S5P1) + (size_t)(l * 64 + g) * PF_ELEMS;
    bf16* P2 = (bf16*)(P.ws + WS_S5P2) + (size_t)(l * 64 + g) * PF_ELEMS;
    bf16* KT = (bf16*)(P.ws + WS_S5K) + (size_t)(l * 64 + g) * KT_ELEMS;
    if (part == 0) for (int fl = tid; fl < 16384; fl += 512) {
        const int lane = fl & 63, ks = (fl >> 6) & 63, mb = fl >> 12;
        const int row = 32 * mb + (lane & 31), p = row & 63, isim = row >> 6, c0 = 8 * (lane >> 5);
        const f32x2 w = pw[(63 - ks) * 64 + p], f = fz[p];
        const float zr = w.x * f.x - w.y * f.y, zi = w.x * f.y + w.y * f.x;
        float v[8];
#pragma unroll
        for (int j = 0; j < 8; ++j) { const float br = bre[p * 16 + c0 + j], bi = bim[p * 16 + c0 + j]; v[j] = isim ? (zr * bi + zi * br) : (zr * br - zi * bi); }
        u32x4 o; o.x = pg8::cvt_pk_bf16(v[0], v[1]); o.y = pg8::cvt_pk_bf16(v[2], v[3]); o.z = pg8::cvt_pk_bf16(v[4], v[5]); o.w = pg8::cvt_pk_bf16(v[6], v[7]);
        *(u32x4*)(P1 + (size_t)fl * 8) = o;
    }
    if (part == 1) for (int fl = tid; fl < 16384; fl += 512) {
        const int lane = fl & 63, ks = (fl >> 6) & 7, rb = fl >> 9;
        const int r = lane & 31, t = 2 * rb + (r >> 4), c = r & 15, kk0 = 16 * ks + 8 * (lane >> 5);
        float v[8];
#pragma unroll
        for (int j = 0; j < 8; ++j) { const int kk = kk0 + j, p = kk & 63; const f32x2 w = pw[(t + 1) * 64 + p];
            const float cr = cre[c * 64 + p], ci = cim[c * 64 + p];
            v[j] = (kk >> 6) ? -(cr * w.y + ci * w.x) : (cr * w.x - ci * w.y); }
        u32x4 o; o.x = pg8::cvt_pk_bf16(v[0], v[1]); o.y = pg8::cvt_pk_bf16(v[2], v[3]); o.z = pg8::cvt_pk_bf16(v[4], v[5]); o.w = pg8::cvt_pk_bf16(v[6], v[7]);
        *(u32x4*)(P2 + (size_t)fl * 8) = o;
    }
    if (part >= 2) for (int pr_ = (part - 2) * 512 + tid; pr_ < (part - 1) * 512; pr_ += 512) {
        const int tau = pr_ >> 4, c = pr_ & 15;
        float acc[16];
#pragma unroll
        for (int j = 0; j < 16; ++j) acc[j] = 0.f;
        for (int p = 0; p < 64; ++p) {
            const f32x2 w = pw[tau * 64 + p], f = fz[p];
            const float zr = w.x * f.x - w.y * f.y, zi = w.x * f.y + w.y * f.x;
            const float cr = cre[c * 64 + p], ci = cim[c * 64 + p];
            const float czr = cr * zr - ci * zi, czi = cr * zi + ci * zr;
#pragma unroll
            for (int q = 0; q < 4; ++q) { const f32x4 br4 = *(const LAS f32x4*)(bre + p * 16 + 4 * q), bi4 = *(const LAS f32x4*)(bim + p * 16 + 4 * q);
#pragma unroll
                for (int e = 0; e < 4; ++e) acc[4 * q + e] += czr * br4[e] - czi * bi4[e]; }
        }
        u32x4 o0, o1; o0.x = pg8::cvt_pk_bf16(acc[0], acc[1]); o0.y = pg8::cvt_pk_bf16(acc[2], acc[3]); o0.z = pg8::cvt_pk_bf16(acc[4], acc[5]); o0.w = pg8::cvt_pk_bf16(acc[6], acc[7]);
        o1.x = pg8::cvt_pk_bf16(acc[8], acc[9]); o1.y = pg8::cvt_pk_bf16(acc[10], acc[11]); o1.z = pg8::cvt_pk_bf16(acc[12], acc[13]); o1.w = pg8::cvt_pk_bf16(acc[14], acc[15]);
        u32x4* dst = (u32x4*)(KT + (size_t)(tau + 1) * 256 + c * 16); dst[0] = o0; dst[1] = o1;
    }
    if (part == 2 && tid < 32) ((u32x4*)KT)[tid] = (u32x4){0u, 0u, 0u, 0u};
}

__device__ __forceinline__ void unit(const Params& P, LAS unsigned char* lds, const int l, const int b, const int g) {
    const int tid = otid(), wid = __builtin_amdgcn_readfirstlane(tid >> 6), lane = tid & 63, n32 = lane & 31, hi = lane >> 5;
    const bf16* KT = (const bf16*)(P.ws + WS_S5K) + (size_t)(l * 64 + g) * KT_ELEMS;
    const bf16x8* P1 = (const bf16x8*)((const bf16*)(P.ws + WS_S5P1) + (size_t)(l * 64 + g) * PF_ELEMS);
    const bf16x8* P2 = (const bf16x8*)((const bf16*)(P.ws + WS_S5P2) + (size_t)(l * 64 + g) * PF_ELEMS);
    const f32x2* AL = (const f32x2*)(P.ws + WS_S5AL) + (l * 64 + g) * 64;
    const bf16* ub = (const bf16*)(P.out + SUG_OFF) + (size_t)(b * 64 + g) * SEQ * 16;
    bf16* yb = (bf16*)(P.ws + WS_Y5) + (size_t)b * SEQ * 1024 + g * 16;
    const float* dsk = P.in[22] + l * 1024 + g * 16;
    LAS float* Sl = (LAS float*)(lds + L_S);
    LAS float* car = (LAS float*)(lds + L_CARRY);
    __syncthreads();
    { u32x4 kt[5];
#pragma unroll
      for (int it = 0; it < 5; ++it) { const int i = tid + 512 * it; if (i < KT_BYTES / 16) kt[it] = ((const u32x4*)KT)[i]; }
      __builtin_amdgcn_sched_barrier(0);
#pragma unroll
      for (int it = 0; it < 5; ++it) { const int i = tid + 512 * it; if (i < KT_BYTES / 16) ((LAS u32x4*)(lds + L_KT))[i] = kt[it]; } }
    const f32x4 dvA = *(const f32x4*)(dsk + 4 * hi), dvB = *(const f32x4*)(dsk + 8 + 4 * hi);
    if (tid < 128) car[tid] = 0.f;
    u32x4 ua0[4], ua1[4];
#define S5_LOADU(hh_) do { _Pragma("unroll") for (int it = 0; it < 4; ++it) { const int rr = tid + 512 * it, n = rr >> 6, s = rr & 63; \
        const u32x4* src = (const u32x4*)(ub + (size_t)((32 * (hh_) + n) * 64 + s) * 16); ua0[it] = src[0]; ua1[it] = src[1]; } } while (0)
    S5_LOADU(0);
    for (int hh = 0; hh < 2; ++hh) {
        __builtin_amdgcn_sched_barrier(0);
#pragma unroll
        for (int it = 0; it < 4; ++it) { const int rr = tid + 512 * it, n = rr >> 6, s = rr & 63;
            *(LAS u32x4*)(lds + L_U + n * UCOL + s * 32) = ua0[it]; *(LAS u32x4*)(lds + L_U + n * UCOL + s * 32 + 16) = ua1[it]; }
        __syncthreads();
        {
            const int mb = wid & 3, kh = wid >> 2;
            f32x16 acc0 = f32x16{}, acc1 = f32x16{};
            const bf16x8* pa = P1 + (size_t)(mb * 64 + kh * 32) * 64 + lane;
            LAS const unsigned char* ua = lds + L_U + n32 * UCOL + hi * 16 + kh * 32 * 32;
#pragma unroll 1
            for (int kb = 0; kb < 4; ++kb) {
                const bf16x8* qa = pa + 4 * 64;
                bf16x8 fa[8];
#pragma unroll
                for (int i = 0; i < 4; ++i) { fa[i] = pa[i * 64]; fa[4 + i] = qa[i * 64]; }
                __builtin_amdgcn_sched_barrier(0);
#pragma unroll
                for (int i = 0; i < 8; i += 2) {
                    acc0 = __builtin_amdgcn_mfma_f32_32x32x16_bf16(fa[i], *(LAS const bf16x8*)(ua + i * 32), acc0, 0, 0, 0);
                    acc1 = __builtin_amdgcn_mfma_f32_32x32x16_bf16(fa[i + 1], *(LAS const bf16x8*)(ua + (i + 1) * 32), acc1, 0, 0, 0); }
                __builtin_amdgcn_sched_barrier(0);
                pa += 8 * 64; ua += 8 * 32;
            }
            acc0 += acc1;
            if (kh == 1) {
#pragma unroll
                for (int r = 0; r < 16; ++r) Sl[n32 * SROW + 32 * mb + (r & 3) + 8 * (r >> 2) + 4 * hi] = acc0[r];
            }
            __syncthreads();
            if (kh == 0) {
#pragma unroll
                for (int r = 0; r < 16; ++r) Sl[n32 * SROW + 32 * mb + (r & 3) + 8 * (r >> 2) + 4 * hi] += acc0[r];
            }
        }
        __syncthreads();
        if (tid < 64) {
            const int p = tid; const f32x2 al = AL[p];
            float xr = car[p], xi = car[64 + p];
            float sre[32], sim[32];
#pragma unroll
            for (int n = 0; n < 32; ++n) { sre[n] = Sl[n * SROW + p]; sim[n] = Sl[n * SROW + 64 + p]; }
#pragma unroll
            for (int n = 0; n < 32; ++n) {
                *(LAS bf16*)(lds + L_XB + n * XCOL + p * 2) = (bf16)f2bf(xr); *(LAS bf16*)(lds + L_XB + n * XCOL + (64 + p) * 2) = (bf16)f2bf(xi);
                const float nx = al.x * xr - al.y * xi + sre[n], ni = al.x * xi + al.y * xr + sim[n]; xr = nx; xi = ni; }
            car[p] = xr; car[64 + p] = xi;
        }
        __syncthreads();
        if (hh == 0) { S5_LOADU(1); __builtin_amdgcn_sched_barrier(0); }
        for (int q4 = 0; q4 < 4; ++q4) {
            const int rb = (q4 == 0) ? wid : (q4 == 1) ? 15 - wid : (q4 == 2) ? 16 + wid : 31 - wid;
            const int t0 = 2 * rb;
            f32x16 acc = f32x16{};
            bf16x8 pf[8];
            { const bf16x8* p2 = P2 + (size_t)(rb * 8) * 64 + lane;
#pragma unroll
              for (int ks = 0; ks < 8; ++ks) pf[ks] = p2[ks * 64]; }
            LAS const unsigned char* ka = lds + L_KT + (t0 + 1) * 512 + n32 * 32 + hi * 16;
            LAS const unsigned char* ua = lds + L_U + n32 * UCOL + hi * 16;
            f32x16 acc2 = f32x16{};
#pragma unroll 4
            for (int s0 = 0; s0 <= t0 + 1; s0 += 2) {
                acc = __builtin_amdgcn_mfma_f32_32x32x16_bf16(*(LAS const bf16x8*)(ka - s0 * 512), *(LAS const bf16x8*)(ua + s0 * 32), acc, 0, 0, 0);
                acc2 = __builtin_amdgcn_mfma_f32_32x32x16_bf16(*(LAS const bf16x8*)(ka - (s0 + 1) * 512), *(LAS const bf16x8*)(ua + (s0 + 1) * 32), acc2, 0, 0, 0); }
            LAS const unsigned char* xa = lds + L_XB + n32 * XCOL + hi * 16;
#pragma unroll
            for (int ks = 0; ks < 8; ks += 2) {
                acc = __builtin_amdgcn_mfma_f32_32x32x16_bf16(pf[ks], *(LAS const bf16x8*)(xa + ks * 32), acc, 0, 0, 0);
                acc2 = __builtin_amdgcn_mfma_f32_32x32x16_bf16(pf[ks + 1], *(LAS const bf16x8*)(xa + (ks + 1) * 32), acc2, 0, 0, 0); }
            acc += acc2;
#pragma unroll
            for (int r4 = 0; r4 < 4; ++r4) {
                const int t = t0 + (r4 >> 1), c0 = 8 * (r4 & 1) + 4 * hi;
                const u32x2 uw = *(LAS const u32x2*)(lds + L_U + n32 * UCOL + t * 32 + c0 * 2);
                const f32x4 dv = (r4 & 1) ? dvB : dvA;
                const float u0 = __uint_as_float(uw.x << 16), u1 = __uint_as_float(uw.x & 0xffff0000u), u2 = __uint_as_float(uw.y << 16), u3 = __uint_as_float(uw.y & 0xffff0000u);
                const float y0 = geluf_(acc[4 * r4 + 0] + dv[0] * u0), y1 = geluf_(acc[4 * r4 + 1] + dv[1] * u1);
                const float y2 = geluf_(acc[4 * r4 + 2] + dv[2] * u2), y3 = geluf_(acc[4 * r4 + 3] + dv[3] * u3);
                u32x2 w; w.x = pk2(y0, y1); w.y = pk2(y2, y3);
                *(u32x2*)(yb + (size_t)((32 * hh + n32) * 64 + t) * 1024 + c0) = w;
            }
        }
        asm volatile("s_waitcnt lgkmcnt(0)" ::: "memory"); __builtin_amdgcn_s_barrier(); asm volatile("" ::: "memory");
    }
#undef S5_LOADU
}
}

namespace a1 {
typedef float f32x16 __attribute__((ext_vector_type(16)));
__device__ __forceinline__ void norm_task(const Params& P, LAS unsigned char* lds, const int l, const int blk, const int vec) {
    const int tid = otid(), wid = __builtin_amdgcn_readfirstlane(tid >> 6), lane = tid & 63;
    int off; const float* nw;
    if (vec < 4) { off = O_MQ + vec * 128; nw = P.in[4]; }
    else if (vec < 8) { off = O_MK + (vec - 4) * 128; nw = P.in[5]; }
    else if (vec < 12) { off = O_NQ + (vec - 8) * 128; nw = P.in[6]; }
    else if (vec == 12) { off = O_KS; nw = P.in[8]; }
    else { off = O_KW; nw = P.in[9]; }
    nw += l * 128;
    const float2* cs = (const float2*)(P.ws + WS_ROPE);
    bf16* base = (bf16*)(P.ws + WS_PROJ) + (size_t)(blk * 256 + wid * 32) * NP + off;
    const int pos0 = (blk * 256 + wid * 32) % SEQ;
    const float wa = nw[lane], wb = nw[lane + 64];
    float sa = 0.f, sb = 0.f;
#pragma unroll 4
    for (int i = 0; i < 32; ++i) {
        bf16* v = base + (size_t)i * NP;
        float a = bf2f(v[lane]), b = bf2f(v[lane + 64]);
        const float ss = wave_sum(a * a + b * b);
        const float r = 1.0f / sqrtf(ss * (1.0f / 128.0f) + EPSN);
        a = a * r * wa; b = b * r * wb;
        const float other = __shfl_xor(a, 16);
        if (lane < 32) { const float2 c = cs[(pos0 + i) * 16 + (lane & 15)]; a = (lane < 16) ? (a * c.x - other * c.y) : (a * c.x + other * c.y); }
        v[lane] = (bf16)f2bf(a); v[lane + 64] = (bf16)f2bf(b);
        sa += a; sb += b;
    }
    if (vec >= 4 && vec < 8) {
        LAS float* red = (LAS float*)lds;
        red[wid * 128 + lane] = sa; red[wid * 128 + lane + 64] = sb;
        __syncthreads();
        if (tid < 128) { float s = 0.f;
#pragma unroll
            for (int w = 0; w < 8; ++w) s += red[w * 128 + tid];
            const int b = blk >> 4, n = blk & 15, h = vec - 4;
            ((float*)(P.ws + WS_KMEAN))[((size_t)(b * 4 + h) * 16 + n) * 128 + tid] = s * (1.0f / 256.0f); }
    }
}
__device__ __forceinline__ void gates_task(const Params& P, LAS unsigned char* lds, const int l, const int task) {
    const int tid = otid(), wid = __builtin_amdgcn_readfirstlane(tid >> 6), lane = tid & 63, r32 = lane & 31, hi = lane >> 5;
    const bf16* xb = (const bf16*)(P.ws + WS_XB) + (size_t)(task * 64 + r32) * DM + wid * 256 + 8 * hi;
    const bf16x8* wf = (const bf16x8*)(P.ws + WS_WGF) + ((size_t)l * 128 + wid * 16) * 64 + lane;
    f32x16 acc0 = f32x16{}, acc1 = f32x16{};
#pragma unroll 1
    for (int kb = 0; kb < 2; ++kb) {
        bf16x8 a0[8], a1[8], bw[8];
        const bf16* xq = xb + (size_t)32 * DM;
#pragma unroll
        for (int k = 0; k < 8; ++k) { a0[k] = *(const bf16x8*)(xb + 16 * k); a1[k] = *(const bf16x8*)(xq + 16 * k); bw[k] = wf[k * 64]; }
        __builtin_amdgcn_sched_barrier(0);
#pragma unroll
        for (int k = 0; k < 8; ++k) { acc0 = __builtin_amdgcn_mfma_f32_32x32x16_bf16(a0[k], bw[k], acc0, 0, 0, 0); acc1 = __builtin_amdgcn_mfma_f32_32x32x16_bf16(a1[k], bw[k], acc1, 0, 0, 0); }
        __builtin_amdgcn_sched_barrier(0);
        xb += 128; wf += 8 * 64;
    }
    LAS float* red = (LAS float*)lds;
    LAS float* rsl = red + 8 * 64 * 12;
    if (r32 < 12) {
#pragma unroll
        for (int r = 0; r < 16; ++r) { const int rw = (r & 3) + 8 * (r >> 2) + 4 * hi;
            red[(wid * 64 + rw) * 12 + r32] = acc0[r]; red[(wid * 64 + 32 + rw) * 12 + r32] = acc1[r]; }
    }
    if (tid < 64) rsl[tid] = ((const float*)(P.ws + WS_RS))[task * 64 + tid];
    __syncthreads();
    for (int i = tid; i < 64 * 12; i += 512) { float s = 0.f;
#pragma unroll
        for (int w = 0; w < 8; ++w) s += red[w * 768 + i];
        __hip_atomic_store((unsigned*)(P.ws + WS_GATES) + (size_t)task * 768 + i, __float_as_uint(sigmoidf_(s * rsl[i / 12])), __ATOMIC_RELAXED, __HIP_MEMORY_SCOPE_AGENT); }
}
__device__ __forceinline__ void cmp_task(const Params& P, LAS unsigned char* lds, const int l, const int which, const int b, const int nb) {
    const int tid = otid(), wid = __builtin_amdgcn_readfirstlane(tid >> 6), lane = tid & 63, r32 = lane & 31, hi = lane >> 5;
    const int n0 = 32 * nb, cb = wid & 3, kh = wid >> 2;
    LAS float* red = (LAS float*)lds;
    LAS bf16* hid = (LAS bf16*)(lds + 4 * 32 * 33 * 4);
    LAS float* ot = (LAS float*)(lds + 4 * 32 * 33 * 4 + 32 * 136 * 2);
    {
        const int n = min(n0 + r32, NCMP - 1);
        const bf16* tokbase = (const bf16*)(P.ws + WS_PROJ) + (size_t)(b * SEQ + 16 * n) * NP + (which ? O_VC : O_KC) + 8 * hi;
        const bf16x8* wf = (const bf16x8*)(P.ws + WS_W1F) + ((size_t)((l * 2 + which) * 4 + cb) * 256 + kh * 128) * 64 + lane;
        const bf16* tok = tokbase + (size_t)(kh * 16) * NP;
        f32x16 acc = f32x16{}, acc2 = f32x16{};
#pragma unroll 1
        for (int t = 0; t < 16; ++t) {
            bf16x8 A[8], Bf[8];
            const bf16x8* wq = wf + 4 * 64;
#pragma unroll
            for (int k = 0; k < 4; ++k) { A[k] = *(const bf16x8*)(tok + k * 16); A[4 + k] = *(const bf16x8*)(tok + (4 + k) * 16); Bf[k] = wf[k * 64]; Bf[4 + k] = wq[k * 64]; }
            __builtin_amdgcn_sched_barrier(0);
#pragma unroll
            for (int k = 0; k < 8; k += 2) { acc = __builtin_amdgcn_mfma_f32_32x32x16_bf16(A[k], Bf[k], acc, 0, 0, 0); acc2 = __builtin_amdgcn_mfma_f32_32x32x16_bf16(A[k + 1], Bf[k + 1], acc2, 0, 0, 0); }
            __builtin_amdgcn_sched_barrier(0);
            tok += NP; wf += 8 * 64;
        }
        acc += acc2;
        if (kh == 1) {
#pragma unroll
            for (int r = 0; r < 16; ++r) red[(cb * 32 + (r & 3) + 8 * (r >> 2) + 4 * hi) * 33 + r32] = acc[r];
        }
        __syncthreads();
        if (kh == 0) { float cst = 0.f;
            { const float* cp = (const float*)(P.ws + WS_CST) + (size_t)((l * 2 + which) * 64) * 128 + cb * 32 + r32;
#pragma unroll 1
              for (int s0 = 0; s0 < 64; s0 += 16) {
                  float cv[16];
#pragma unroll
                  for (int i = 0; i < 16; ++i) cv[i] = cp[i * 128];
                  __builtin_amdgcn_sched_barrier(0);
#pragma unroll
                  for (int i = 0; i < 16; ++i) cst += cv[i];
                  __builtin_amdgcn_sched_barrier(0);
                  cp += 16 * 128; } }
#pragma unroll
            for (int r = 0; r < 16; ++r) { const int rw = (r & 3) + 8 * (r >> 2) + 4 * hi;
                hid[rw * 136 + cb * 32 + r32] = (bf16)f2bf(geluf_(acc[r] + red[(cb * 32 + rw) * 33 + r32] + cst)); } }
        __syncthreads();
    }
    if (wid < 4) {
        const bf16x8* w2f = (const bf16x8*)(P.ws + WS_W2F) + ((size_t)((l * 2 + which) * 4 + wid) * 8) * 64 + lane;
        f32x16 acc = f32x16{};
        bf16x8 wb[8];
#pragma unroll
        for (int ks = 0; ks < 8; ++ks) wb[ks] = w2f[ks * 64];
        __builtin_amdgcn_sched_barrier(0);
#pragma unroll
        for (int ks = 0; ks < 8; ++ks) acc = __builtin_amdgcn_mfma_f32_32x32x16_bf16(*(const LAS bf16x8*)(hid + r32 * 136 + 16 * ks + 8 * hi), wb[ks], acc, 0, 0, 0);
#pragma unroll
        for (int r = 0; r < 16; ++r) ot[((r & 3) + 8 * (r >> 2) + 4 * hi) * 132 + wid * 32 + r32] = acc[r];
    }
    __syncthreads();
    {
        const int r = tid >> 4, jg = tid & 15, j2 = jg * 8;
        float o[8];
        { const f32x4 oa = *(const LAS f32x4*)(ot + r * 132 + j2), ob = *(const LAS f32x4*)(ot + r * 132 + j2 + 4);
#pragma unroll
          for (int e = 0; e < 4; ++e) { o[e] = oa[e]; o[4 + e] = ob[e]; } }
        const int n = n0 + r;
        if (which == 0) {
            float ss = 0.f;
#pragma unroll
            for (int e = 0; e < 8; ++e) ss += o[e] * o[e];
            ss += __shfl_xor(ss, 1); ss += __shfl_xor(ss, 2); ss += __shfl_xor(ss, 4); ss += __shfl_xor(ss, 8);
            const float rs = 1.0f / sqrtf(ss * (1.0f / 128.0f) + EPSN);
            const float* kcn = P.in[7] + l * 128 + j2;
            const float2* cs = (const float2*)(P.ws + WS_ROPE) + (size_t)min(16 * n + 31, SEQ - 1) * 16 + (jg & 1) * 8;
#pragma unroll
            for (int e = 0; e < 8; ++e) { o[e] = o[e] * rs * kcn[e];
                const float other = __shfl_xor(o[e], 2);
                if (jg < 4) { const float2 c = cs[e]; o[e] = (jg < 2) ? (o[e] * c.x - other * c.y) : (o[e] * c.x + other * c.y); } }
        }
        u32x4 w; w.x = pk2(o[0], o[1]); w.y = pk2(o[2], o[3]); w.z = pk2(o[4], o[5]); w.w = pk2(o[6], o[7]);
        if (n >= NCMP) w = (u32x4){0u, 0u, 0u, 0u};
        { bf16* dst = (bf16*)(P.ws + WS_CMPB) + ((size_t)(which * NB + b) * 256 + n) * 128 + j2;
          asm volatile("global_store_dwordx4 %0, %1, off sc1" :: "v"(dst), "v"(w) : "memory"); }
    }
}
__device__ __forceinline__ void prep_w1(const Params& P, LAS unsigned char* lds) {
    const int tid = otid();
    const int gt = blockIdx.x * 512 + tid, GT = gridDim.x * 512;
    for (int fl = gt; fl < NL * 2 * 65536; fl += GT) {
        const int lw = fl >> 16, rem = fl & 65535, lane = rem & 63, ks = (rem >> 6) & 255, cb = rem >> 14;
        const float* w1 = P.in[(lw & 1) ? 14 : 12] + (size_t)(lw >> 1) * 4096 * 128;
        const float* src = w1 + (size_t)(16 * ks + 8 * (lane >> 5)) * 128 + 32 * cb + (lane & 31);
        u32x4 o; o.x = pk2(src[0], src[128]); o.y = pk2(src[256], src[384]); o.z = pk2(src[512], src[640]); o.w = pk2(src[768], src[896]);
        *(u32x4*)((bf16*)(P.ws + WS_W1F) + (size_t)fl * 8) = o;
    }
    for (int fl = gt; fl < NL * 2 * 4 * 8 * 64; fl += GT) {
        const int lw = fl >> 11, cb = (fl >> 9) & 3, ks = (fl >> 6) & 7, lane = fl & 63;
        const float* w2 = P.in[(lw & 1) ? 15 : 13] + (size_t)(lw >> 1) * 16384 + (size_t)(16 * ks + 8 * (lane >> 5)) * 128 + 32 * cb + (lane & 31);
        u32x4 o; o.x = pk2(w2[0], w2[128]); o.y = pk2(w2[256], w2[384]); o.z = pk2(w2[512], w2[640]); o.w = pk2(w2[768], w2[896]);
        *(u32x4*)((bf16*)(P.ws + WS_W2F) + (size_t)fl * 8) = o;
    }
    for (int fl = gt; fl < NL * 128 * 64; fl += GT) {
        const int l = fl >> 13, ks = (fl >> 6) & 127, lane = fl & 63, n = lane & 31, k0 = 16 * ks + 8 * (lane >> 5);
        float v[8];
#pragma unroll
        for (int e = 0; e < 8; ++e) v[e] = (n < 12) ? P.in[1][l * DM + k0 + e] * P.in[2][(size_t)l * DM * INW + (size_t)(k0 + e) * INW + SRC_NG + n] : 0.f;
        u32x4 o; o.x = pk2(v[0], v[1]); o.y = pk2(v[2], v[3]); o.z = pk2(v[4], v[5]); o.w = pk2(v[6], v[7]);
        *(u32x4*)((bf16*)(P.ws + WS_WGF) + (size_t)fl * 8) = o;
    }
    for (int t = blockIdx.x; t < NL * 2 * 64; t += gridDim.x) {
        const int lw = t >> 6, sl = t & 63;
        const float* w1 = P.in[(lw & 1) ? 14 : 12] + (size_t)(lw >> 1) * 4096 * 128;
        const float* pe = P.in[(lw & 1) ? 11 : 10] + (size_t)(lw >> 1) * 4096;
        const int j = tid & 127, kq = tid >> 7;
        float s = 0.f;
#pragma unroll
        for (int i = 0; i < 16; ++i) { const int k = sl * 64 + kq * 16 + i; s += pe[k] * w1[(size_t)k * 128 + j]; }
        LAS float* red = (LAS float*)lds;
        __syncthreads();
        red[tid] = s;
        __syncthreads();
        if (tid < 128) ((float*)(P.ws + WS_CST))[(size_t)t * 128 + tid] = (red[tid] + red[128 + tid]) + (red[256 + tid] + red[384 + tid]);
    }
}
}

__device__ __forceinline__ void unit_done(unsigned* cnt) {
    asm volatile("s_waitcnt vmcnt(0)" ::: "memory");
    __syncthreads();
    if (otid() == 0) { __builtin_amdgcn_fence(__ATOMIC_RELEASE, "agent"); asm volatile("s_waitcnt vmcnt(0)" ::: "memory");
        __hip_atomic_fetch_add(cnt, 1u, __ATOMIC_RELAXED, __HIP_MEMORY_SCOPE_AGENT); }
}
__device__ __forceinline__ void unit_done_wt(unsigned* cnt) {
    asm volatile("s_waitcnt vmcnt(0)" ::: "memory");
    __syncthreads();
    if (otid() == 0) __hip_atomic_fetch_add(cnt, 1u, __ATOMIC_RELAXED, __HIP_MEMORY_SCOPE_AGENT);
}
__device__ __forceinline__ void unit_wait(unsigned* cnt, unsigned target) {
    if (otid() == 0) { unsigned sp = 0u;
        while (__hip_atomic_load(cnt, __ATOMIC_RELAXED, __HIP_MEMORY_SCOPE_AGENT) < target) { __builtin_amdgcn_s_sleep(4); if (++sp > (1u << 22)) break; }
        __builtin_amdgcn_fence(__ATOMIC_ACQUIRE, "agent"); asm volatile("s_waitcnt vmcnt(0)" ::: "memory"); }
    __syncthreads();
}
struct OneUnit { int pm, pn; __device__ __forceinline__ bool next(int i, pg8::Unit& u) const { if (i != 0) return false; u.pm = pm; u.pn = pn; return true; } };

__device__ __forceinline__ void phase_mid(const Params& P, LAS unsigned char* lds, int l) {
    unsigned* ctl = (unsigned*)(P.ws + WS_CTL) + 64 * 8 * l;
    const int* order = (const int*)(P.ws + WS_ORDER);
    LAS int* slot = (LAS int*)(lds + LDS_BYTES - 64);
    bool small_ok = false; unsigned s5_ok = 0u;
    for (;;) {
        __syncthreads();
        if (otid() == 0) slot[0] = (int)__hip_atomic_fetch_add(ctl, 1u, __ATOMIC_RELAXED, __HIP_MEMORY_SCOPE_AGENT);
        __syncthreads();
        const int u = slot[0];
        if (u >= 1344) break;
        if (u < 64) { a1::cmp_task(P, lds, l, u >> 5, (u >> 3) & 3, u & 7); unit_done_wt(ctl + 64); }
        else if (u < 320) { a1::gates_task(P, lds, l, u - 64); unit_done_wt(ctl + 64); }
        else if (u < 576) { const int v = u - 320; s5::unit(P, lds, l, v >> 6, v & 63); unit_done(ctl + 128 + 64 * (v >> 6)); }
        else if (u < 1088) { const int id = order[u - 576];
            if (id < 256) { if (!small_ok) { unit_wait(ctl + 64, 320u); small_ok = true; } att::nsa_unit(P, lds, id >> 6, id & 63); }
            else { const int v = id - 256; att::moba_unit(P, lds, v >> 6, (v >> 4) & 3, v & 15); } }
        else { const int t = u - 1088, pm = t >> 2, b = pm >> 4;
            if (!((s5_ok >> b) & 1u)) { unit_wait(ctl + 128 + 64 * b, 64u); s5_ok |= 1u << b; }
            pg8::Gemm g{(const bf16*)(P.ws + WS_Y5), (const bf16*)(P.ws + WS_GLU + l * GLU_BYTES), NT, 1024, 1024, 1024};
            OneUnit S{pm, t & 3};
            EpiGlu E{(bf16*)(P.ws + WS_MIXED), (const bf16*)(P.ws + WS_Y5), (const bf16*)(P.ws + WS_PROJ)};
            pg8::gemm_phase<EpiGlu, OneUnit>(lds, g, S, E); }
    }
}

#define XB_TMO      128
#define XB_XCNT(j)  (256  + 64 * (j))
#define XB_XSUB(j)  (1280 + 64 * (j))
#define XB_XGEN(j)  (2304 + 64 * (j))
#define XB_TOP      3328
#define XB_TOPGEN   3392
#define XCD_BAR_WORDS 3456
#define XB_SPIN_CAP (1u << 18)
__device__ __forceinline__ unsigned xb_ld(unsigned* p)              { return __hip_atomic_load(p, __ATOMIC_RELAXED, __HIP_MEMORY_SCOPE_AGENT); }
__device__ __forceinline__ unsigned xb_add(unsigned* p, unsigned v) { return __hip_atomic_fetch_add(p, v, __ATOMIC_RELAXED, __HIP_MEMORY_SCOPE_AGENT); }
__device__ __forceinline__ unsigned xb_xcc_id() { return (unsigned)__builtin_amdgcn_s_getreg((3 << 11) | 20) & 0xFu; }
#define XB_SPIN(cond, bar) do { unsigned _sp = 0; while (cond) { __builtin_amdgcn_s_sleep(1); \
    if ((++_sp & 255u) == 0u) { if (xb_ld(&(bar)[XB_TMO])) break; if (_sp > XB_SPIN_CAP) { atomicAdd(&(bar)[XB_TMO], 1u); break; } } } } while (0)
struct XcdBarrier { unsigned* bar; unsigned x; volatile LAS unsigned* st; };
__device__ __forceinline__ XcdBarrier xcd_barrier_post(unsigned* bar, volatile LAS unsigned* st) {
    XcdBarrier b; b.bar = bar; b.x = xb_xcc_id(); b.st = st;
    if (threadIdx.x == 0) (void)xb_add(&bar[XB_XCNT(b.x)], 1u);
    return b;
}
__device__ __forceinline__ void xcd_barrier_complete(unsigned* bar, unsigned x, unsigned& nloc, unsigned& nx) {
    const unsigned G = gridDim.x * gridDim.y * gridDim.z;
    const unsigned lane = (unsigned)otid() & 63u;
    unsigned sum, cnt, mine, sp = 0u;
    for (;;) {
        const unsigned c = (lane < 16u) ? xb_ld(&bar[XB_XCNT(lane)]) : 0u;
        sum = c;
#pragma unroll
        for (int o = 1; o < 16; o <<= 1) sum += __shfl_xor(sum, o);
        sum = __shfl(sum, 0);
        cnt = (unsigned)__popcll(__ballot(c > 0u));
        mine = __shfl(c, (int)x);
        if (sum == G) break;
        __builtin_amdgcn_s_sleep(1);
        if ((++sp & 255u) == 0u) { if (xb_ld(&bar[XB_TMO])) break; if (sp > XB_SPIN_CAP) { if (lane == 0u) atomicAdd(&bar[XB_TMO], 1u); break; } }
    }
    nloc = mine > 0u ? mine : 1u; nx = cnt > 0u ? cnt : 1u;
}
__device__ __forceinline__ void xcd_barrier(const XcdBarrier& b) {
    asm volatile("s_waitcnt vmcnt(0)" ::: "memory");
    __syncthreads();
    if (threadIdx.x < 64 && b.st[0] == 0u) {
        unsigned nloc0, nx0; xcd_barrier_complete(b.bar, b.x, nloc0, nx0);
        if (threadIdx.x == 0) { b.st[0] = nloc0; b.st[1] = nx0; }
        asm volatile("s_waitcnt lgkmcnt(0)" ::: "memory");
    }
    if (threadIdx.x == 0) {
        unsigned* bar = b.bar;
        __builtin_amdgcn_s_waitcnt(0);
        unsigned nloc = b.st[0], nx = b.st[1];
        const unsigned old = xb_add(&bar[XB_XSUB(b.x)], 1u);
        const unsigned gen = old / nloc;
        if (old + 1u == (gen + 1u) * nloc) {
            __builtin_amdgcn_fence(__ATOMIC_RELEASE, "agent");
            asm volatile("s_waitcnt vmcnt(0)" ::: "memory");
            const unsigned og = xb_add(&bar[XB_TOP], 1u);
            const unsigned tg = og / nx;
            if (og + 1u == (tg + 1u) * nx) xb_add(&bar[XB_TOPGEN], 1u);
            else XB_SPIN(xb_ld(&bar[XB_TOPGEN]) == tg, bar);
            __builtin_amdgcn_fence(__ATOMIC_ACQUIRE, "agent");
            xb_add(&bar[XB_XGEN(b.x)], 1u);
            asm volatile("s_waitcnt vmcnt(0)" ::: "memory");
        } else {
            XB_SPIN(xb_ld(&bar[XB_XGEN(b.x)]) == gen, bar);
            __builtin_amdgcn_fence(__ATOMIC_ACQUIRE, "agent");
            asm volatile("s_waitcnt vmcnt(0)" ::: "memory");
        }
    }
    __syncthreads();
}

__global__ void __launch_bounds__(512, 2) k_mega(Params P) {
    extern __shared__ __attribute__((aligned(16))) unsigned char lds_raw[];
    LAS unsigned char* lds = (LAS unsigned char*)lds_raw;
    const int lo = P.ph_lo, hi = P.ph_hi;
#define IN(k) (lo <= (k) && (k) < hi)
    volatile LAS unsigned* bst = (volatile LAS unsigned*)(lds + LDS_BYTES - 32);
    if (threadIdx.x < 2) bst[threadIdx.x] = 0u;
    __syncthreads();
    const XcdBarrier bar = xcd_barrier_post((unsigned*)(P.ws + WS_CTL) + 4096, bst);
#define SEAM(k) do { if (IN(k) && IN((k) + 1)) xcd_barrier(bar); } while (0)
    if (IN(0)) phase_prep(P, lds);
    SEAM(0);
    for (int l = 0; l < NL; ++l) {
        if (IN(1 + 3 * l)) phase_gemm1(P, lds, l);
        SEAM(1 + 3 * l);
        if (IN(2 + 3 * l)) phase_mid(P, lds, l);
        SEAM(2 + 3 * l);
        if (IN(3 + 3 * l)) phase_out(P, lds, l);
        SEAM(3 + 3 * l);
    }
#undef SEAM
#undef IN
}

extern "C" void kernel_launch(void* const* d_in, const int* in_sizes, int n_in, void* d_out, int out_size, void* d_ws, size_t ws_size, hipStream_t stream) {
    static int grid = 0;
    if (grid == 0) {
        if (ws_size < WS_END) { fprintf(stderr, "kernel_launch: workspace too small (%zu < %zu)\n", ws_size, (size_t)WS_END); grid = -1; return; }
        int dev = 0, cus = 0;
        hipGetDevice(&dev); hipDeviceGetAttribute(&cus, hipDeviceAttributeMultiprocessorCount, dev);
        hipFuncSetAttribute((const void*)k_mega, hipFuncAttributeMaxDynamicSharedMemorySize, LDS_BYTES);
        int per_cu = 0;
        hipOccupancyMaxActiveBlocksPerMultiprocessor(&per_cu, (const void*)k_mega, 512, LDS_BYTES);
        if (per_cu < 1) { fprintf(stderr, "kernel_launch: occupancy query says %d blocks per CU\n", per_cu); per_cu = 1; }
        grid = (cus > 0 ? cus : 256) * 1;
    }
    if (grid < 0) return;
    unsigned char* ws = (unsigned char*)d_ws;
    Params P{};
    for (int i = 0; i < 25; ++i) P.in[i] = (const float*)d_in[i];
    P.out = (float*)d_out; P.ws = ws;
    hipMemsetAsync(ws + WS_CTL, 0, 32768, stream);
    P.ph_lo = 0; P.ph_hi = 7;
    void* args[] = {&P};
    hipError_t e = hipLaunchCooperativeKernel((const void*)k_mega, dim3(grid), dim3(512), args, LDS_BYTES, stream);
    if (e != hipSuccess) fprintf(stderr, "kernel_launch: cooperative launch failed: %s (grid %d)\n", hipGetErrorString(e), grid);
}
```

Measured before the change: 1.835 ms.

## Move RMS-scale reduction into next GEMM, register NSA accumulators, prefetch KV tiles

The per-row inverse-RMS computation no longer runs through a last-arriver atomic counter in the output GEMM epilogue. Each block of the next layer's input GEMM now recomputes it for its own row tiles from the partial sums of squares. NSA branch accumulation moves from a global scratch buffer into packed bf16 registers, and the first K/V tile of the selection and window passes is preloaded during the preceding epilogue. Smaller changes: selection row-masking is done softly, S5 output stores are widened via permlane swaps, syncthreads become plain barriers, and a fence is reordered in the cross-XCD barrier. The risks are redundant rs recomputation, bf16 rounding of intermediate NSA accumulators, and extra register pressure.

```diff
diff --git a/kernel.hip b/kernel.hip
--- a/kernel.hip
+++ b/kernel.hip
@@ -91,6 +91,7 @@
 __device__ __forceinline__ unsigned pk2(float lo, float hi) { return f2bf(lo) | (f2bf(hi) << 16); }
 __device__ __forceinline__ float2 ld2(const bf16* p, int lane) { const unsigned w = ((const unsigned*)p)[lane]; return make_float2(__uint_as_float(w << 16), __uint_as_float(w & 0xffff0000u)); }
 
+__device__ __forceinline__ void st16_wt(const void* p, u32x4 v) { asm volatile("global_store_dwordx4 %0, %1, off sc1\n\ts_nop 1" :: "v"(p), "v"(v) : "memory"); }
 namespace pg8 {
 constexpr int BM = 256, BK = 64, HALF = 128, HTB = HALF * BK * 2, STAGE_BYTES = 8 * HTB, NXCD = 8, WGM = 8;
 __host__ __device__ __forceinline__ int lds_byte(int r, int c) { const int st = (r >> 4) * 2 + (c >> 5), rr = r & 15, cc = c & 31, ob = rr * 64 + cc * 2; return st * 1024 + (ob ^ (((ob >> 9) & 1) << 5)); }
@@ -356,7 +357,7 @@
 };
 struct EpiOut {
     static constexpr bool PERM = true;
-    float* out; bf16* xb; float* ssqp; int last; float* rs; unsigned* cnt; LAS unsigned* fl;
+    float* out; bf16* xb; float* ssqp; int last;
     struct Pre {};
     __device__ __forceinline__ Pre pre(const pg8::Unit&, int) const { return Pre{}; }
     __device__ __forceinline__ void operator()(const f32x4 (&acc)[2][2][4][2], const pg8::Unit& u, int wr, int wc, int fr, int fq, const Pre&) const {
@@ -391,23 +392,8 @@
                 }
                 if (!last) {
                     ss += __shfl_xor(ss, 16); ss += __shfl_xor(ss, 32);
-                    if (fq == 0) __hip_atomic_store((unsigned*)(ssqp + row * 32 + u.pn * 4 + wc), __float_as_uint(ss), __ATOMIC_RELAXED, __HIP_MEMORY_SCOPE_AGENT);
+                    if (fq == 0) ssqp[row * 32 + u.pn * 4 + wc] = ss;
                 }
-            }
-        }
-        if (!last) {
-            const int tid = otid();
-            asm volatile("s_waitcnt vmcnt(0)" ::: "memory"); __builtin_amdgcn_s_barrier();
-            if (tid == 0) {
-                const unsigned old = __hip_atomic_fetch_add(cnt + u.pm, 1u, __ATOMIC_RELAXED, __HIP_MEMORY_SCOPE_AGENT);
-                if (old == 7u) { __builtin_amdgcn_fence(__ATOMIC_ACQUIRE, "agent"); asm volatile("s_waitcnt vmcnt(0)" ::: "memory"); }
-                fl[0] = old; }
-            asm volatile("s_waitcnt lgkmcnt(0)" ::: "memory"); __builtin_amdgcn_s_barrier(); asm volatile("" ::: "memory");
-            if (fl[0] == 7u) { asm volatile("; last arriver" ::: "memory");
-                if (tid < 256) { const f32x4* sp = (const f32x4*)(ssqp + (size_t)(u.pm * 256 + tid) * 32); float s = 0.f;
-#pragma unroll
-                    for (int i = 0; i < 8; ++i) { const f32x4 v = sp[i]; s += (v[0] + v[1]) + (v[2] + v[3]); }
-                    rs[u.pm * 256 + tid] = 1.0f / sqrtf(s * (1.0f / DM) + EPSN); }
             }
         }
     }
@@ -462,13 +448,16 @@
         const f32x4* xr = (const f32x4*)(x + (size_t)m * DM) + lane;
         u32x2* o8 = (u32x2*)(xb + (size_t)m * DM) + lane;
         float s = 0.f;
-        f32x4 xv[8];
-#pragma unroll
-        for (int j = 0; j < 8; ++j) xv[j] = xr[64 * j];
-        __builtin_amdgcn_sched_barrier(0);
-#pragma unroll
-        for (int j = 0; j < 8; ++j) { const f32x4 v = xv[j]; s += (v[0] * v[0] + v[1] * v[1]) + (v[2] * v[2] + v[3] * v[3]); u32x2 w; w.x = pk2(v[0], v[1]); w.y = pk2(v[2], v[3]); o8[64 * j] = w; }
-        __builtin_amdgcn_sched_barrier(0);
+#pragma unroll
+        for (int hq = 0; hq < 2; ++hq) {
+            f32x4 xv[4];
+#pragma unroll
+            for (int j = 0; j < 4; ++j) xv[j] = xr[64 * (4 * hq + j)];
+            __builtin_amdgcn_sched_barrier(0);
+#pragma unroll
+            for (int j = 0; j < 4; ++j) { const f32x4 v = xv[j]; s += (v[0] * v[0] + v[1] * v[1]) + (v[2] * v[2] + v[3] * v[3]); u32x2 w; w.x = pk2(v[0], v[1]); w.y = pk2(v[2], v[3]); o8[64 * (4 * hq + j)] = w; }
+            __builtin_amdgcn_sched_barrier(0);
+        }
         s = wave_sum(s);
         if (lane == 0) rs[m] = 1.0f / sqrtf(s * (1.0f / DM) + EPSN);
     }
@@ -494,6 +483,20 @@
 __device__ __forceinline__ void phase_gemm1(const Params& P, LAS unsigned char* lds, int l) {
     pg8::Gemm g{(const bf16*)(P.ws + WS_XB), (const bf16*)(P.ws + WS_WIN + l * WIN_BYTES), NT, NP, DM, DM};
     pg8::StaticOrder S; S.init(NT, NP, gridDim.x, blockIdx.x, 1);
+    if (l > 0) {
+        const int tid = otid(); float* rs = (float*)(P.ws + WS_RS); const float* ssqp = (const float*)(P.ws + WS_SSQP);
+        int lastpm = -1;
+        for (int i = 0; ; ++i) { pg8::Unit u; if (!S.next(i, u)) break;
+            if (u.pm != lastpm) { lastpm = u.pm;
+                if (tid < 256) { const f32x4* sp = (const f32x4*)(ssqp + (size_t)(u.pm * 256 + tid) * 32); f32x4 v[8];
+#pragma unroll
+                    for (int q = 0; q < 8; ++q) v[q] = sp[q];
+                    float sm = 0.f;
+#pragma unroll
+                    for (int q = 0; q < 8; ++q) sm += (v[q][0] + v[q][1]) + (v[q][2] + v[q][3]);
+                    rs[u.pm * 256 + tid] = 1.0f / sqrtf(sm * (1.0f / DM) + EPSN); } } }
+        asm volatile("s_waitcnt vmcnt(0)" ::: "memory"); __syncthreads();
+    }
     EpiProj E{(bf16*)(P.ws + WS_PROJ), (bf16*)(P.out + SUG_OFF), (const float*)(P.ws + WS_RS), P.in[4] + l * 128, P.in[5] + l * 128, P.in[6] + l * 128, P.in[8] + l * 128, P.in[9] + l * 128,
               (const float2*)(P.ws + WS_ROPE), (float*)(P.ws + WS_KMEAN), lds + 131072};
     pg8::gemm_phase<EpiProj, pg8::StaticOrder>(lds, g, S, E);
@@ -501,7 +504,7 @@
 __device__ __forceinline__ void phase_out(const Params& P, LAS unsigned char* lds, int l) {
     pg8::Gemm g{(const bf16*)(P.ws + WS_MIXED), (const bf16*)(P.ws + WS_WOUT + l * WOUT_BYTES), NT, DM, DM, DM};
     pg8::StaticOrder S; S.init(NT, DM, gridDim.x, blockIdx.x);
-    EpiOut E{P.out, (bf16*)(P.ws + WS_XB), (float*)(P.ws + WS_SSQP), l == NL - 1 ? 1 : 0, (float*)(P.ws + WS_RS), (unsigned*)(P.ws + WS_CTL) + 2048 + 64 * l, (LAS unsigned*)(lds + 131072 + 12288)};
+    EpiOut E{P.out, (bf16*)(P.ws + WS_XB), (float*)(P.ws + WS_SSQP), l == NL - 1 ? 1 : 0};
     pg8::gemm_phase<EpiOut, pg8::StaticOrder>(lds, g, S, E);
 }
 
@@ -566,11 +569,17 @@
 #undef TRRD
 }
 
+struct Stage4 { bf16x8 k0, k1, v0, v1; };
+__device__ __forceinline__ Stage4 att_preload(const bf16* Kp, const bf16* Vp, const int kvs, const int j) {
+    const int tid = otid(), sr = tid >> 4, sc = (tid & 15) * 8;
+    const size_t r0 = (size_t)(j * 64 + sr) * kvs + sc, r1 = r0 + (size_t)32 * kvs;
+    Stage4 s; s.v0 = *(const bf16x8*)(Vp + r0); s.v1 = *(const bf16x8*)(Vp + r1); s.k0 = *(const bf16x8*)(Kp + r0); s.k1 = *(const bf16x8*)(Kp + r1); return s;
+}
 template <bool IMP>
 __device__ __forceinline__ void attn_tiles(LAS unsigned char* lds, const bf16x8 (&qr)[8], const bf16* Kp, const bf16* Vp, const int kvs,
                                            unsigned long long tilemask, const int pos, const int wlo, const int whi, const unsigned W,
                                            const unsigned long long rowmask, const int shift,
-                                           f32x16 (&o)[4], float& m_reg, float& l_reg, float (&imp)[32]) {
+                                           f32x16 (&o)[4], float& m_reg, float& l_reg, float (&imp)[32], const bool has_pre = false, const Stage4 pre = Stage4{}) {
     const int tid = otid(), wid = __builtin_amdgcn_readfirstlane(tid >> 6), lane = tid & 63, r32 = lane & 31, hi = lane >> 5;
     LAS unsigned char* V_lds = lds + OFF_V; LAS unsigned char* K_lds = lds + OFF_K;
     LAS float* al_l = (LAS float*)(lds + OFF_WS) + wid * 64 + 32;
@@ -586,7 +595,8 @@
         *(LAS bf16x8*)(V_lds + (bf_) * SHM_V + vst0) = st_v0; *(LAS bf16x8*)(V_lds + (bf_) * SHM_V + vst1) = st_v1; } while (0)
     if (tilemask == 0ull) return;
     int j = __ffsll((long long)tilemask) - 1; tilemask &= tilemask - 1;
-    A_LOAD(j); A_WRITE(0);
+    if (has_pre) { st_k0 = pre.k0; st_k1 = pre.k1; st_v0 = pre.v0; st_v1 = pre.v1; } else A_LOAD(j);
+    A_WRITE(0);
     LDSBAR();
     int jn = -1;
     if (tilemask) { jn = __ffsll((long long)tilemask) - 1; tilemask &= tilemask - 1; A_LOAD(jn); }
@@ -600,7 +610,8 @@
             const bool needm = (kb + 63 > wlo) || ((long long)kb + (long long)W <= (long long)whi);
             if (needm) { asm volatile("; boundary tile" ::: "memory"); mask_tile(p0, p1, qm - kb, W); }
             const bool rowsel = ((rowmask >> (kb >> shift)) & 1ull) != 0ull;
-            if (!__all(rowsel)) { asm volatile("; row-select mask" ::: "memory"); const float NEG = -__builtin_inff();
+            const bool softsel = !needm;
+            if (!softsel && !__all(rowsel)) { asm volatile("; row-select mask" ::: "memory"); const float NEG = -__builtin_inff();
 #pragma unroll
                 for (int r = 0; r < 16; ++r) { p0[r] = rowsel ? p0[r] : NEG; p1[r] = rowsel ? p1[r] : NEG; } }
             float pmax;
@@ -611,12 +622,14 @@
               pmax = fmaxf(fmaxf(m0, m3), fmaxf(m6, m9)); }
             { auto rr = __builtin_amdgcn_permlane32_swap(__float_as_uint(pmax), __float_as_uint(pmax), false, false);
               pmax = fmaxf(__uint_as_float(rr[0]), __uint_as_float(rr[1])); }
+            if (softsel && !rowsel) pmax = -__builtin_inff();
             float mn, alpha;
             if (__all((pmax - m_reg) * SCALE <= THR)) { mn = m_reg; alpha = 1.f; }
             else { mn = fmaxf(m_reg, pmax); alpha = __builtin_amdgcn_exp2f((m_reg - mn) * C2); m_reg = mn; }
-            const float mnL = -mn * C2;
-#pragma unroll
-            for (int r = 0; r < 16; ++r) { p0[r] = __builtin_amdgcn_exp2f(fmaf(p0[r], C2, mnL)); p1[r] = __builtin_amdgcn_exp2f(fmaf(p1[r], C2, mnL)); }
+            const bool off_ = softsel && !rowsel;
+            const float mnL = off_ ? -__builtin_inff() : -mn * C2, c2e = off_ ? 0.f : C2;
+#pragma unroll
+            for (int r = 0; r < 16; ++r) { p0[r] = __builtin_amdgcn_exp2f(fmaf(p0[r], c2e, mnL)); p1[r] = __builtin_amdgcn_exp2f(fmaf(p1[r], c2e, mnL)); }
             float ps;
             { float s0 = (p0[0] + p0[1]) + (p0[2] + p0[3]), s1 = (p0[4] + p0[5]) + (p0[6] + p0[7]), s2 = (p0[8] + p0[9]) + (p0[10] + p0[11]), s3 = (p0[12] + p0[13]) + (p0[14] + p0[15]);
               float s4 = (p1[0] + p1[1]) + (p1[2] + p1[3]), s5_ = (p1[4] + p1[5]) + (p1[6] + p1[7]), s6 = (p1[8] + p1[9]) + (p1[10] + p1[11]), s7 = (p1[12] + p1[13]) + (p1[14] + p1[15]);
@@ -674,30 +687,41 @@
 }
 
 template <int BR>
-__device__ __forceinline__ void nsa_epi(const f32x16 (&o)[4], const float il, LAS float* li_l, float* accb, const float* gt, int r32, int hi, bf16* mixed, const bf16* zb) {
+__device__ __forceinline__ void nsa_epi(const f32x16 (&o)[4], const float il, LAS float* li_l, unsigned (&oacc)[4][8], const float* gt, int r32, int hi, bf16* mixed, const bf16* zb) {
     asm volatile("" : "+v"(r32), "+v"(hi));
     if (hi == 0) li_l[r32] = il;
     asm volatile("s_waitcnt lgkmcnt(0)" ::: "memory");
-#pragma unroll
-    for (int rh = 0; rh < 2; ++rh) {
-        float sv[8], av[8][4], zv[8][4];
-#pragma unroll
-        for (int q = 0; q < 8; ++q) { const int r = rh * 8 + q, rw = crow(r, hi);
-            sv[q] = li_l[rw] * gt[rw * 12 + BR];
-#pragma unroll
-            for (int d0 = 0; d0 < 4; ++d0) { const int col = d0 * 32 + r32;
-                if (BR >= 1) av[q][d0] = accb[rw * 128 + col];
-                if (BR == 2) zv[q][d0] = bf2f(zb[(size_t)rw * NP + col]); } }
-#pragma unroll
-        for (int q = 0; q < 8; ++q) { const int r = rh * 8 + q, rw = crow(r, hi);
-#pragma unroll
-            for (int d0 = 0; d0 < 4; ++d0) { const int col = d0 * 32 + r32;
-                if (BR == 0) accb[rw * 128 + col] = o[d0][r] * sv[q];
-                else if (BR == 1) accb[rw * 128 + col] = av[q][d0] + o[d0][r] * sv[q];
-                else { const float v = (av[q][d0] + o[d0][r] * sv[q]) * siluf_(zv[q][d0]);
+    if constexpr (BR < 2) {
+        float sv[16];
+#pragma unroll
+        for (int r = 0; r < 16; ++r) { const int rw = crow(r, hi); sv[r] = li_l[rw] * gt[rw * 12 + BR]; }
+#pragma unroll
+        for (int d0 = 0; d0 < 4; ++d0)
+#pragma unroll
+            for (int r = 0; r < 16; r += 2) {
+                float a0 = o[d0][r] * sv[r], a1 = o[d0][r + 1] * sv[r + 1];
+                if (BR == 1) { const unsigned w = oacc[d0][r >> 1]; a0 += __uint_as_float(w << 16); a1 += __uint_as_float(w & 0xffff0000u); }
+                oacc[d0][r >> 1] = cvtpk(a0, a1); }
+    } else {
+#pragma unroll
+        for (int rh = 0; rh < 2; ++rh) {
+            float sv[8], zv[8][4];
+#pragma unroll
+            for (int q = 0; q < 8; ++q) { const int r = rh * 8 + q, rw = crow(r, hi);
+                sv[q] = li_l[rw] * gt[rw * 12 + BR];
+#pragma unroll
+                for (int d0 = 0; d0 < 4; ++d0) zv[q][d0] = bf2f(zb[(size_t)rw * NP + d0 * 32 + r32]); }
+#pragma unroll
+            for (int q = 0; q < 8; ++q) { const int r = rh * 8 + q, rw = crow(r, hi);
+#pragma unroll
+                for (int d0 = 0; d0 < 4; ++d0) { const int col = d0 * 32 + r32;
+                    const unsigned w = oacc[d0][r >> 1];
+                    const float ac = (r & 1) ? __uint_as_float(w & 0xffff0000u) : __uint_as_float(w << 16);
+                    const float v = (ac + o[d0][r] * sv[q]) * siluf_(zv[q][d0]);
                     const float vn = __shfl_xor(v, 1);
-                    if ((r32 & 1) == 0) *(unsigned*)(mixed + (size_t)rw * DM + col) = cvtpk(v, vn); } } }
-        asm volatile("" ::: "memory");
+                    if ((r32 & 1) == 0) *(unsigned*)(mixed + (size_t)rw * DM + col) = cvtpk(v, vn); } }
+            asm volatile("" ::: "memory");
+        }
     }
 }
 
@@ -712,12 +736,13 @@
 #pragma unroll
     for (int d0 = 0; d0 < 8; ++d0) qr[d0] = *(const bf16x8*)(prow + O_NQ + head * 128 + d0 * 16 + hi * 8);
     LAS float* li_l = (LAS float*)(lds + OFF_WS) + wid * 64;
-    float* accb = P.out + ((size_t)blockIdx.x * 256 + wid * 32) * 128;
+    unsigned oacc[4][8];
     const float* gt = (const float*)(P.ws + WS_GATES) + (size_t)(b * SEQ + trow) * 12 + head * 3;
     const bf16* cmpk = (const bf16*)(P.ws + WS_CMPB) + (size_t)(0 * NB + b) * 256 * 128;
     const bf16* cmpv = (const bf16*)(P.ws + WS_CMPB) + (size_t)(1 * NB + b) * 256 * 128;
     f32x16 o[4]; float m_reg, l_reg;
     float dummy[32];
+    Stage4 pre_sel, pre_win;
     {
         float imp[32];
 #pragma unroll
@@ -730,7 +755,8 @@
         const int ntile = (maxc >> 6) + 1;
         attn_tiles<true>(lds, qr, cmpk, cmpv, 128, (1ull << ntile) - 1ull, posc, wloc, whic, WINF, ~0ull, 12, o, m_reg, l_reg, imp);
         const float il = l_reg > 0.f ? 1.f / l_reg : 0.f;
-        nsa_epi<0>(o, il, li_l, accb, gt, r32, hi, nullptr, nullptr);
+        pre_sel = att_preload(pb + O_KS, pb + O_VS, NP, 0); __builtin_amdgcn_sched_barrier(0);
+        nsa_epi<0>(o, il, li_l, oacc, gt, r32, hi, nullptr, nullptr);
         LAS float* impH = (LAS float*)lds;
         LAS float* ih = impH + ((head * 64 + half * 32 + r32) * 64);
 #pragma unroll
@@ -774,8 +800,9 @@
 #pragma unroll
         for (int d = 0; d < 4; ++d) o[d] = f32x16{};
         m_reg = -1e30f; l_reg = 0.f;
-        attn_tiles<false>(lds, qr, pb + O_KS, pb + O_VS, NP, selt, pos, trow, trow + 31, WINF, rowmask, 6, o, m_reg, l_reg, dummy);
-        nsa_epi<1>(o, 1.f / l_reg, li_l, accb, gt, r32, hi, nullptr, nullptr);
+        attn_tiles<false>(lds, qr, pb + O_KS, pb + O_VS, NP, selt, pos, trow, trow + 31, WINF, rowmask, 6, o, m_reg, l_reg, dummy, (selt & 1ull) != 0ull, pre_sel);
+        { const int lo_ = c > 8 ? c - 8 : 0; pre_win = att_preload(pb + O_KW, pb + O_VW, NP, lo_); __builtin_amdgcn_sched_barrier(0); }
+        nsa_epi<1>(o, 1.f / l_reg, li_l, oacc, gt, r32, hi, nullptr, nullptr);
     }
     {
 #pragma unroll
@@ -784,10 +811,10 @@
         const int lo = c > 8 ? c - 8 : 0;
         const unsigned long long upto = (c == 63) ? ~0ull : ((1ull << (c + 1)) - 1ull);
         const unsigned long long wt = upto & ~((1ull << lo) - 1ull);
-        attn_tiles<false>(lds, qr, pb + O_KW, pb + O_VW, NP, wt, pos, trow, trow + 31, 512u, ~0ull, 12, o, m_reg, l_reg, dummy);
+        attn_tiles<false>(lds, qr, pb + O_KW, pb + O_VW, NP, wt, pos, trow, trow + 31, 512u, ~0ull, 12, o, m_reg, l_reg, dummy, true, pre_win);
         bf16* mixed = (bf16*)(P.ws + WS_MIXED) + (size_t)(b * SEQ + trow) * DM + 512 + head * 128;
         const bf16* zb = pb + (size_t)trow * NP + O_NZ + head * 128;
-        nsa_epi<2>(o, 1.f / l_reg, li_l, accb, gt, r32, hi, mixed, zb);
+        nsa_epi<2>(o, 1.f / l_reg, li_l, oacc, gt, r32, hi, mixed, zb);
     }
 }
 
@@ -847,14 +874,15 @@
     bf16* mixed = (bf16*)(P.ws + WS_MIXED) + (size_t)(b * SEQ + trow) * DM + h * 128;
     const bf16* zb = pb + (size_t)trow * NP + O_MZ + h * 128;
 #pragma unroll
-    for (int rh = 0; rh < 2; ++rh) {
-        float zv[8][4];
-#pragma unroll
-        for (int q = 0; q < 8; ++q) { const int rw = crow(rh * 8 + q, hi);
+    for (int rh = 0; rh < 1; ++rh) {
+        float zv[16][4];
+#pragma unroll
+        for (int q = 0; q < 16; ++q) { const int rw = crow(q, hi);
 #pragma unroll
             for (int d0 = 0; d0 < 4; ++d0) zv[q][d0] = bf2f(zb[(size_t)rw * NP + d0 * 32 + r32]); }
-#pragma unroll
-        for (int q = 0; q < 8; ++q) { const int r = rh * 8 + q, rw = crow(r, hi); const float s = li_l[rw];
+        asm volatile("" ::: "memory");
+#pragma unroll
+        for (int q = 0; q < 16; ++q) { const int r = q, rw = crow(r, hi); const float s = li_l[rw];
 #pragma unroll
             for (int d0 = 0; d0 < 4; ++d0) { const int col = d0 * 32 + r32;
                 const float v = o[d0][r] * s * siluf_(zv[q][d0]);
@@ -1047,15 +1075,21 @@
                 acc2 = __builtin_amdgcn_mfma_f32_32x32x16_bf16(pf[ks + 1], *(LAS const bf16x8*)(xa + (ks + 1) * 32), acc2, 0, 0, 0); }
             acc += acc2;
 #pragma unroll
-            for (int r4 = 0; r4 < 4; ++r4) {
-                const int t = t0 + (r4 >> 1), c0 = 8 * (r4 & 1) + 4 * hi;
-                const u32x2 uw = *(LAS const u32x2*)(lds + L_U + n32 * UCOL + t * 32 + c0 * 2);
-                const f32x4 dv = (r4 & 1) ? dvB : dvA;
-                const float u0 = __uint_as_float(uw.x << 16), u1 = __uint_as_float(uw.x & 0xffff0000u), u2 = __uint_as_float(uw.y << 16), u3 = __uint_as_float(uw.y & 0xffff0000u);
-                const float y0 = geluf_(acc[4 * r4 + 0] + dv[0] * u0), y1 = geluf_(acc[4 * r4 + 1] + dv[1] * u1);
-                const float y2 = geluf_(acc[4 * r4 + 2] + dv[2] * u2), y3 = geluf_(acc[4 * r4 + 3] + dv[3] * u3);
-                u32x2 w; w.x = pk2(y0, y1); w.y = pk2(y2, y3);
-                *(u32x2*)(yb + (size_t)((32 * hh + n32) * 64 + t) * 1024 + c0) = w;
+            for (int tt = 0; tt < 2; ++tt) {
+                const int t = t0 + tt;
+                u32x2 wv[2];
+#pragma unroll
+                for (int p = 0; p < 2; ++p) { const int r4 = 2 * tt + p, c0 = 8 * p + 4 * hi;
+                    const u32x2 uw = *(LAS const u32x2*)(lds + L_U + n32 * UCOL + t * 32 + c0 * 2);
+                    const f32x4 dv = p ? dvB : dvA;
+                    const float u0 = __uint_as_float(uw.x << 16), u1 = __uint_as_float(uw.x & 0xffff0000u), u2 = __uint_as_float(uw.y << 16), u3 = __uint_as_float(uw.y & 0xffff0000u);
+                    const float y0 = geluf_(acc[4 * r4 + 0] + dv[0] * u0), y1 = geluf_(acc[4 * r4 + 1] + dv[1] * u1);
+                    const float y2 = geluf_(acc[4 * r4 + 2] + dv[2] * u2), y3 = geluf_(acc[4 * r4 + 3] + dv[3] * u3);
+                    wv[p].x = pk2(y0, y1); wv[p].y = pk2(y2, y3); }
+                const auto rx = __builtin_amdgcn_permlane32_swap(wv[0].x, wv[1].x, false, false);
+                const auto ry = __builtin_amdgcn_permlane32_swap(wv[0].y, wv[1].y, false, false);
+                u32x4 w16; w16.x = rx[0]; w16.y = ry[0]; w16.z = rx[1]; w16.w = ry[1];
+                st16_wt(yb + (size_t)((32 * hh + n32) * 64 + t) * 1024 + 8 * hi, w16);
             }
         }
         asm volatile("s_waitcnt lgkmcnt(0)" ::: "memory"); __builtin_amdgcn_s_barrier(); asm volatile("" ::: "memory");
@@ -1217,7 +1251,7 @@
         u32x4 w; w.x = pk2(o[0], o[1]); w.y = pk2(o[2], o[3]); w.z = pk2(o[4], o[5]); w.w = pk2(o[6], o[7]);
         if (n >= NCMP) w = (u32x4){0u, 0u, 0u, 0u};
         { bf16* dst = (bf16*)(P.ws + WS_CMPB) + ((size_t)(which * NB + b) * 256 + n) * 128 + j2;
-          asm volatile("global_store_dwordx4 %0, %1, off sc1" :: "v"(dst), "v"(w) : "memory"); }
+          st16_wt(dst, w); }
     }
 }
 __device__ __forceinline__ void prep_w1(const Params& P, LAS unsigned char* lds) {
@@ -1286,14 +1320,14 @@
     LAS int* slot = (LAS int*)(lds + LDS_BYTES - 64);
     bool small_ok = false; unsigned s5_ok = 0u;
     for (;;) {
-        __syncthreads();
+        asm volatile("s_waitcnt lgkmcnt(0)" ::: "memory"); __builtin_amdgcn_s_barrier(); asm volatile("" ::: "memory");
         if (otid() == 0) slot[0] = (int)__hip_atomic_fetch_add(ctl, 1u, __ATOMIC_RELAXED, __HIP_MEMORY_SCOPE_AGENT);
-        __syncthreads();
+        asm volatile("s_waitcnt lgkmcnt(0)" ::: "memory"); __builtin_amdgcn_s_barrier(); asm volatile("" ::: "memory");
         const int u = slot[0];
         if (u >= 1344) break;
         if (u < 64) { a1::cmp_task(P, lds, l, u >> 5, (u >> 3) & 3, u & 7); unit_done_wt(ctl + 64); }
         else if (u < 320) { a1::gates_task(P, lds, l, u - 64); unit_done_wt(ctl + 64); }
-        else if (u < 576) { const int v = u - 320; s5::unit(P, lds, l, v >> 6, v & 63); unit_done(ctl + 128 + 64 * (v >> 6)); }
+        else if (u < 576) { const int v = u - 320; s5::unit(P, lds, l, v >> 6, v & 63); unit_done_wt(ctl + 128 + 64 * (v >> 6)); }
         else if (u < 1088) { const int id = order[u - 576];
             if (id < 256) { if (!small_ok) { unit_wait(ctl + 64, 320u); small_ok = true; } att::nsa_unit(P, lds, id >> 6, id & 63); }
             else { const int v = id - 256; att::moba_unit(P, lds, v >> 6, (v >> 4) & 3, v & 15); } }
@@ -1364,8 +1398,8 @@
             const unsigned tg = og / nx;
             if (og + 1u == (tg + 1u) * nx) xb_add(&bar[XB_TOPGEN], 1u);
             else XB_SPIN(xb_ld(&bar[XB_TOPGEN]) == tg, bar);
+            xb_add(&bar[XB_XGEN(b.x)], 1u);
             __builtin_amdgcn_fence(__ATOMIC_ACQUIRE, "agent");
-            xb_add(&bar[XB_XGEN(b.x)], 1u);
             asm volatile("s_waitcnt vmcnt(0)" ::: "memory");
         } else {
             XB_SPIN(xb_ld(&bar[XB_XGEN(b.x)]) == gen, bar);
```

Measured after the change: 1.790 ms. -2.4%, faster.
